# Performance work log

Hardware: AMD Instinct MI355X
Metric: run time of the kernel (lower is better)

Reference implementation:

```python
"""Hybrid interleaved linear-recurrent decoder: one inference step for a prompt group and a sample group.

Layer i uses token mixer (i mod 3): 0 = GLA (gated linear attention with low-rank gate, chunked),
1 = gated DeltaNet (short causal conv on q/k/v, per-head decay, chunked delta rule),
2 = S5 (groups of 16 channels, each driving a 64-dim complex diagonal state, associative scan, GLU).
Each mixer branch carries a SiLU gate path (Mamba-block style) and is the only sub-layer of its layer.
Residual update is DeepNorm post-norm: x <- LayerNorm(ALPHA_RES * x + branch(x)).

Inputs:
  x_prompt (BATCH, SEQ, D_MODEL), x_sample (DEC_BATCH, DEC_SEQ, D_MODEL)
  state_gla      (N_GLA, DEC_BATCH, GLA_HEADS, GLA_DK, GLA_DV)   GLA recurrent matrix state
  state_gdn      (N_GDN, DEC_BATCH, GDN_HEADS, GDN_DK, GDN_DV)   gated-delta matrix state
  state_gdn_conv (N_GDN, DEC_BATCH, GDN_CONV - 1, GDN_CONV_CH)   last pre-conv q/k/v rows
  state_s5_re, state_s5_im (N_S5, DEC_BATCH, S5_GROUPS, S5_STATE) complex S5 state
  then the weights, stacked over the layers that use each mixer.
Returns the tuple
  (y_prompt (BATCH, SEQ, D_MODEL), y_sample (DEC_BATCH, DEC_SEQ, D_MODEL),
   p_gla, p_gdn, p_gdn_conv, p_s5_re, p_s5_im,   prompt final states, leading dims (N_*, BATCH)
   s_gla, s_gdn, s_gdn_conv, s_s5_re, s_s5_im)   sample updated states, leading dims (N_*, DEC_BATCH)
"""
import math, functools
import jax, jax.numpy as jnp
from jax import lax

D_MODEL = 1024
BATCH = 8
SEQ = 2048
DEPTH = 4
DEC_BATCH = 128
DEC_SEQ = 8

N_MIXERS = 3
N_GLA = (DEPTH + 2) // 3
N_GDN = (DEPTH + 1) // 3
N_S5 = DEPTH // 3
ALPHA_RES = (2 * DEPTH) ** 0.25
BETA_INIT = (8 * DEPTH) ** -0.25
LN_EPS = 1e-5
NORM_EPS = 1e-6
CHUNK = 64

GLA_HEADS = 4
GLA_KW = D_MODEL // 2
GLA_VW = D_MODEL
GLA_DK = GLA_KW // GLA_HEADS
GLA_DV = GLA_VW // GLA_HEADS
GLA_LOWRANK = 16
GLA_TAU = 16.0
GLA_IN = 2 * GLA_KW + 2 * GLA_VW + GLA_LOWRANK

GDN_HEADS = 8
GDN_DK = 128
GDN_DV = 128
GDN_KW = GDN_HEADS * GDN_DK
GDN_VW = GDN_HEADS * GDN_DV
GDN_CONV = 4
GDN_CONV_CH = 2 * GDN_KW + GDN_VW
GDN_IN = GDN_CONV_CH + GDN_VW + 2 * GDN_HEADS

S5_WIDTH = D_MODEL
S5_GROUP = 16
S5_GROUPS = S5_WIDTH // S5_GROUP
S5_STATE = 64
S5_IN = 2 * S5_WIDTH

F32 = jnp.float32


def layer_norm(x, g, b):
    xf = x.astype(F32)
    mu = jnp.mean(xf, -1, keepdims=True)
    var = jnp.mean(jnp.square(xf - mu), -1, keepdims=True)
    return ((xf - mu) * lax.rsqrt(var + LN_EPS) * g.astype(F32) + b.astype(F32)).astype(x.dtype)


def rms_head(o, g):
    return o * lax.rsqrt(jnp.mean(jnp.square(o), -1, keepdims=True) + NORM_EPS) * g.astype(F32)


def l2_normalize(t):
    return t * lax.rsqrt(jnp.sum(jnp.square(t), -1, keepdims=True) + NORM_EPS)


def to_chunks(t, c):
    bt, L = t.shape[:2]
    t = t.reshape((bt, L // c, c) + t.shape[2:])
    return t.transpose((1, 0, 3, 2) + tuple(range(4, t.ndim)))


def from_chunks(t):
    n, bt, h, c, d = t.shape
    return t.transpose(1, 0, 3, 2, 4).reshape(bt, n * c, h, d)


def gla_chunked(q, k, v, log_a, s0):
    L = q.shape[1]
    c = math.gcd(L, CHUNK)
    q, k, v, log_a = (to_chunks(t, c) for t in (q, k, v, log_a))
    b = jnp.cumsum(log_a, axis=-2)
    q_dec = q * jnp.exp(b)
    k_inv = k * jnp.exp(-b)
    k_end = k * jnp.exp(b[..., -1:, :] - b)
    incl = jnp.tril(jnp.ones((c, c), bool))
    att = jnp.where(incl, jnp.einsum('nbhid,nbhjd->nbhij', q_dec, k_inv), 0.0)
    o_intra = jnp.einsum('nbhij,nbhjv->nbhiv', att, v)

    def step(s, inp):
        qd, ke, vv, bl = inp
        o_inter = jnp.einsum('bhid,bhdv->bhiv', qd, s)
        s = s * jnp.exp(bl)[..., None] + jnp.einsum('bhjd,bhjv->bhdv', ke, vv)
        return s, o_inter

    s, o_inter = lax.scan(step, s0, (q_dec, k_end, v, b[..., -1, :]))
    return from_chunks(o_intra + o_inter), s


def gdn_chunked(q, k, v, g, beta, s0):
    L = q.shape[1]
    c = math.gcd(L, CHUNK)
    q, k, v = (to_chunks(t, c) for t in (q, k, v))
    g, beta = to_chunks(g, c), to_chunks(beta, c)
    gc = jnp.cumsum(g, axis=-1)
    incl = jnp.tril(jnp.ones((c, c), bool))
    strict = jnp.tril(jnp.ones((c, c), bool), -1)
    decay = jnp.exp(jnp.where(incl, gc[..., :, None] - gc[..., None, :], -jnp.inf))
    kb = k * beta[..., None]
    a_mat = jnp.where(strict, jnp.einsum('nbhid,nbhjd->nbhij', kb, k) * decay, 0.0)
    lhs = a_mat + jnp.eye(c, dtype=a_mat.dtype)
    solve = functools.partial(lax.linalg.triangular_solve, left_side=True, lower=True, unit_diagonal=True)
    u = solve(lhs, v * beta[..., None])
    w = solve(lhs, kb * jnp.exp(gc)[..., None])
    att = jnp.einsum('nbhid,nbhjd->nbhij', q, k) * decay
    q_dec = q * jnp.exp(gc)[..., None]
    k_end = k * jnp.exp(gc[..., -1:] - gc)[..., None]
    g_end = jnp.exp(gc[..., -1])

    def step(s, inp):
        qd, ke, uu, ww, aa, ge = inp
        v_new = uu - jnp.einsum('bhcd,bhdv->bhcv', ww, s)
        o = jnp.einsum('bhcd,bhdv->bhcv', qd, s) + jnp.einsum('bhij,bhjv->bhiv', aa, v_new)
        s = s * ge[..., None, None] + jnp.einsum('bhcd,bhcv->bhdv', ke, v_new)
        return s, o

    s, o = lax.scan(step, s0, (q_dec, k_end, u, w, att, g_end))
    return from_chunks(o), s


def complex_affine_combine(e1, e2):
    a1r, a1i, b1r, b1i = e1
    a2r, a2i, b2r, b2i = e2
    return (a2r * a1r - a2i * a1i, a2r * a1i + a2i * a1r,
            a2r * b1r - a2i * b1i + b2r, a2r * b1i + a2i * b1r + b2i)


def gla_mixer(x, w_in, w_a2, b_a, norm_g, w_out, s0):
    bt, L, _ = x.shape
    h = jnp.einsum('bld,de->ble', x, w_in).astype(F32)
    q, k, v, r, lr = jnp.split(h, [GLA_KW, 2 * GLA_KW, 2 * GLA_KW + GLA_VW, 2 * GLA_KW + 2 * GLA_VW], axis=-1)
    log_a = jax.nn.log_sigmoid(jnp.einsum('blr,rk->blk', lr, w_a2.astype(F32)) + b_a.astype(F32)) / GLA_TAU
    heads = lambda t, d: t.reshape(bt, L, GLA_HEADS, d)
    o, s = gla_chunked(heads(q, GLA_DK) * GLA_DK ** -0.5, heads(k, GLA_DK), heads(v, GLA_DV),
                       heads(log_a, GLA_DK), s0.astype(F32))
    o = rms_head(o, norm_g) * jax.nn.silu(heads(r, GLA_DV))
    out = jnp.einsum('ble,ed->bld', o.reshape(bt, L, GLA_VW), w_out.astype(F32))
    return out.astype(x.dtype), s


def gdn_mixer(x, w_in, w_conv, a_log, dt_bias, norm_g, w_out, conv0, s0):
    bt, L, _ = x.shape
    h = jnp.einsum('bld,de->ble', x, w_in).astype(F32)
    qkv, z, a, b = jnp.split(h, [GDN_CONV_CH, GDN_CONV_CH + GDN_VW, GDN_CONV_CH + GDN_VW + GDN_HEADS], axis=-1)
    ext = jnp.concatenate([conv0.astype(F32), qkv], axis=1)
    wc = w_conv.astype(F32)
    conv = ext[:, 0:L] * wc[0]
    for t in range(1, GDN_CONV):
        conv = conv + ext[:, t:t + L] * wc[t]
    conv_new = ext[:, L:]
    qkv = jax.nn.silu(conv)
    q, k, v = jnp.split(qkv, [GDN_KW, 2 * GDN_KW], axis=-1)
    q = l2_normalize(q.reshape(bt, L, GDN_HEADS, GDN_DK)) * GDN_DK ** -0.5
    k = l2_normalize(k.reshape(bt, L, GDN_HEADS, GDN_DK))
    v = v.reshape(bt, L, GDN_HEADS, GDN_DV)
    g = -jnp.exp(a_log.astype(F32)) * jax.nn.softplus(a + dt_bias.astype(F32))
    beta = jax.nn.sigmoid(b)
    o, s = gdn_chunked(q, k, v, g, beta, s0.astype(F32))
    o = rms_head(o, norm_g) * jax.nn.silu(z.reshape(bt, L, GDN_HEADS, GDN_DV))
    out = jnp.einsum('ble,ed->bld', o.reshape(bt, L, GDN_VW), w_out.astype(F32))
    return out.astype(x.dtype), conv_new, s


def s5_mixer(x, w_in, lam_re, lam_im, log_dt, b_re, b_im, c_re, c_im, d, w_glu, b_glu, w_out, h0_re, h0_im):
    bt, L, _ = x.shape
    h = jnp.einsum('bld,de->ble', x, w_in).astype(F32)
    u, z = jnp.split(h, [S5_WIDTH], axis=-1)
    ug = u.reshape(bt, L, S5_GROUPS, S5_GROUP)
    lam_re, lam_im = lam_re.astype(F32), lam_im.astype(F32)
    dt = jnp.exp(log_dt.astype(F32))[:, None]
    mag = jnp.exp(lam_re * dt)
    ab_re, ab_im = mag * jnp.cos(lam_im * dt), mag * jnp.sin(lam_im * dt)
    den = jnp.square(lam_re) + jnp.square(lam_im)
    num_re = ab_re - 1.0
    coef_re = (num_re * lam_re + ab_im * lam_im) / den
    coef_im = (ab_im * lam_re - num_re * lam_im) / den
    br, bi = b_re.astype(F32), b_im.astype(F32)
    bb_re = coef_re[..., None] * br - coef_im[..., None] * bi
    bb_im = coef_re[..., None] * bi + coef_im[..., None] * br
    bu_re = jnp.einsum('gpc,blgc->blgp', bb_re, ug)
    bu_im = jnp.einsum('gpc,blgc->blgp', bb_im, ug)
    h0r, h0i = h0_re.astype(F32), h0_im.astype(F32)
    bu_re = bu_re.at[:, 0].add(ab_re * h0r - ab_im * h0i)
    bu_im = bu_im.at[:, 0].add(ab_re * h0i + ab_im * h0r)
    a_re = jnp.broadcast_to(ab_re, bu_re.shape)
    a_im = jnp.broadcast_to(ab_im, bu_im.shape)
    _, _, hs_re, hs_im = lax.associative_scan(complex_affine_combine, (a_re, a_im, bu_re, bu_im), axis=1)
    y = (jnp.einsum('gcp,blgp->blgc', c_re.astype(F32), hs_re)
         - jnp.einsum('gcp,blgp->blgc', c_im.astype(F32), hs_im) + d.astype(F32) * ug)
    y = jax.nn.gelu(y.reshape(bt, L, S5_WIDTH))
    y1, y2 = jnp.split(jnp.einsum('blw,wv->blv', y, w_glu.astype(F32)) + b_glu.astype(F32), 2, axis=-1)
    y = y1 * jax.nn.sigmoid(y2) * jax.nn.silu(z)
    out = jnp.einsum('blw,wd->bld', y, w_out.astype(F32))
    return out.astype(x.dtype), hs_re[:, -1], hs_im[:, -1]


def trunk(x, st_gla, st_gdn, st_conv, st_re, st_im, wts):
    out_gla, out_gdn, out_conv, out_re, out_im = [], [], [], [], []
    for i in range(DEPTH):
        j = i // N_MIXERS
        kind = i % N_MIXERS
        if kind == 0:
            f, s = gla_mixer(x, wts['gla_w_in'][j], wts['gla_w_a2'][j], wts['gla_b_a'][j],
                             wts['gla_norm_g'][j], wts['gla_w_out'][j], st_gla[j])
            out_gla.append(s)
        elif kind == 1:
            f, cv, s = gdn_mixer(x, wts['gdn_w_in'][j], wts['gdn_w_conv'][j], wts['gdn_a_log'][j],
                                 wts['gdn_dt_bias'][j], wts['gdn_norm_g'][j], wts['gdn_w_out'][j],
                                 st_conv[j], st_gdn[j])
            out_gdn.append(s)
            out_conv.append(cv)
        else:
            f, hr, hi = s5_mixer(x, wts['s5_w_in'][j], wts['s5_lam_re'][j], wts['s5_lam_im'][j],
                                 wts['s5_log_dt'][j], wts['s5_b_re'][j], wts['s5_b_im'][j],
                                 wts['s5_c_re'][j], wts['s5_c_im'][j], wts['s5_d'][j],
                                 wts['s5_w_glu'][j], wts['s5_b_glu'][j], wts['s5_w_out'][j],
                                 st_re[j], st_im[j])
            out_re.append(hr)
            out_im.append(hi)
        x = layer_norm(ALPHA_RES * x + f, wts['ln_g'][i], wts['ln_b'][i])
    return (x, jnp.stack(out_gla), jnp.stack(out_gdn), jnp.stack(out_conv),
            jnp.stack(out_re), jnp.stack(out_im))


def setup_inputs(seed: int = 0) -> dict:
    key = jax.random.key(seed)
    ks = iter(jax.random.split(key, 48))
    nrm = lambda shape, scale: jax.random.normal(next(ks), shape, F32) * scale
    uni = lambda shape, lo, hi: jax.random.uniform(next(ks), shape, F32, lo, hi)
    x_prompt = nrm((BATCH, SEQ, D_MODEL), 1.0)
    x_sample = nrm((DEC_BATCH, DEC_SEQ, D_MODEL), 1.0)
    state_gla = nrm((N_GLA, DEC_BATCH, GLA_HEADS, GLA_DK, GLA_DV), 0.1)
    state_gdn = nrm((N_GDN, DEC_BATCH, GDN_HEADS, GDN_DK, GDN_DV), 0.1)
    state_gdn_conv = nrm((N_GDN, DEC_BATCH, GDN_CONV - 1, GDN_CONV_CH), 1.0)
    state_s5_re = nrm((N_S5, DEC_BATCH, S5_GROUPS, S5_STATE), 0.5)
    state_s5_im = nrm((N_S5, DEC_BATCH, S5_GROUPS, S5_STATE), 0.5)
    ln_g = 1.0 + nrm((DEPTH, D_MODEL), 0.01)
    ln_b = nrm((DEPTH, D_MODEL), 0.01)
    gla_w_in = nrm((N_GLA, D_MODEL, GLA_IN), D_MODEL ** -0.5)
    gla_w_a2 = nrm((N_GLA, GLA_LOWRANK, GLA_KW), GLA_LOWRANK ** -0.5)
    gla_b_a = nrm((N_GLA, GLA_KW), 0.1)
    gla_norm_g = 1.0 + nrm((N_GLA, GLA_DV), 0.01)
    gla_w_out = nrm((N_GLA, GLA_VW, D_MODEL), GLA_VW ** -0.5 * BETA_INIT)
    gdn_w_in = nrm((N_GDN, D_MODEL, GDN_IN), D_MODEL ** -0.5)
    gdn_w_conv = nrm((N_GDN, GDN_CONV, GDN_CONV_CH), GDN_CONV ** -0.5)
    gdn_a_log = jnp.log(uni((N_GDN, GDN_HEADS), 1.0, 16.0))
    gdn_dt = jnp.exp(uni((N_GDN, GDN_HEADS), math.log(1e-3), math.log(1e-1)))
    gdn_dt_bias = gdn_dt + jnp.log(-jnp.expm1(-gdn_dt))
    gdn_norm_g = 1.0 + nrm((N_GDN, GDN_DV), 0.01)
    gdn_w_out = nrm((N_GDN, GDN_VW, D_MODEL), GDN_VW ** -0.5 * BETA_INIT)
    s5_w_in = nrm((N_S5, D_MODEL, S5_IN), D_MODEL ** -0.5)
    s5_lam_re = -0.5 + nrm((N_S5, S5_GROUPS, S5_STATE), 0.01)
    s5_lam_im = math.pi * jnp.arange(S5_STATE, dtype=F32) + nrm((N_S5, S5_GROUPS, S5_STATE), 0.01)
    s5_log_dt = uni((N_S5, S5_GROUPS), math.log(1e-3), math.log(1e-1))
    s5_b_re = nrm((N_S5, S5_GROUPS, S5_STATE, S5_GROUP), (2 * S5_GROUP) ** -0.5)
    s5_b_im = nrm((N_S5, S5_GROUPS, S5_STATE, S5_GROUP), (2 * S5_GROUP) ** -0.5)
    s5_c_re = nrm((N_S5, S5_GROUPS, S5_GROUP, S5_STATE), (2 * S5_STATE) ** -0.5)
    s5_c_im = nrm((N_S5, S5_GROUPS, S5_GROUP, S5_STATE), (2 * S5_STATE) ** -0.5)
    s5_d = nrm((N_S5, S5_GROUPS, S5_GROUP), 1.0)
    s5_w_glu = nrm((N_S5, S5_WIDTH, 2 * S5_WIDTH), S5_WIDTH ** -0.5)
    s5_b_glu = nrm((N_S5, 2 * S5_WIDTH), 0.01)
    s5_w_out = nrm((N_S5, S5_WIDTH, D_MODEL), S5_WIDTH ** -0.5 * BETA_INIT)
    return {'x_prompt': x_prompt, 'x_sample': x_sample,
            'state_gla': state_gla, 'state_gdn': state_gdn, 'state_gdn_conv': state_gdn_conv,
            'state_s5_re': state_s5_re, 'state_s5_im': state_s5_im,
            'ln_g': ln_g, 'ln_b': ln_b,
            'gla_w_in': gla_w_in, 'gla_w_a2': gla_w_a2, 'gla_b_a': gla_b_a,
            'gla_norm_g': gla_norm_g, 'gla_w_out': gla_w_out,
            'gdn_w_in': gdn_w_in, 'gdn_w_conv': gdn_w_conv, 'gdn_a_log': gdn_a_log,
            'gdn_dt_bias': gdn_dt_bias, 'gdn_norm_g': gdn_norm_g, 'gdn_w_out': gdn_w_out,
            's5_w_in': s5_w_in, 's5_lam_re': s5_lam_re, 's5_lam_im': s5_lam_im, 's5_log_dt': s5_log_dt,
            's5_b_re': s5_b_re, 's5_b_im': s5_b_im, 's5_c_re': s5_c_re, 's5_c_im': s5_c_im,
            's5_d': s5_d, 's5_w_glu': s5_w_glu, 's5_b_glu': s5_b_glu, 's5_w_out': s5_w_out}


def reference(x_prompt, x_sample, state_gla, state_gdn, state_gdn_conv, state_s5_re, state_s5_im,
              ln_g, ln_b, gla_w_in, gla_w_a2, gla_b_a, gla_norm_g, gla_w_out,
              gdn_w_in, gdn_w_conv, gdn_a_log, gdn_dt_bias, gdn_norm_g, gdn_w_out,
              s5_w_in, s5_lam_re, s5_lam_im, s5_log_dt, s5_b_re, s5_b_im, s5_c_re, s5_c_im,
              s5_d, s5_w_glu, s5_b_glu, s5_w_out):
    wts = dict(ln_g=ln_g, ln_b=ln_b,
               gla_w_in=gla_w_in, gla_w_a2=gla_w_a2, gla_b_a=gla_b_a, gla_norm_g=gla_norm_g,
               gla_w_out=gla_w_out,
               gdn_w_in=gdn_w_in, gdn_w_conv=gdn_w_conv, gdn_a_log=gdn_a_log, gdn_dt_bias=gdn_dt_bias,
               gdn_norm_g=gdn_norm_g, gdn_w_out=gdn_w_out,
               s5_w_in=s5_w_in, s5_lam_re=s5_lam_re, s5_lam_im=s5_lam_im, s5_log_dt=s5_log_dt,
               s5_b_re=s5_b_re, s5_b_im=s5_b_im, s5_c_re=s5_c_re, s5_c_im=s5_c_im, s5_d=s5_d,
               s5_w_glu=s5_w_glu, s5_b_glu=s5_b_glu, s5_w_out=s5_w_out)
    bp = x_prompt.shape[0]
    z_gla = jnp.zeros((N_GLA, bp, GLA_HEADS, GLA_DK, GLA_DV), F32)
    z_gdn = jnp.zeros((N_GDN, bp, GDN_HEADS, GDN_DK, GDN_DV), F32)
    z_conv = jnp.zeros((N_GDN, bp, GDN_CONV - 1, GDN_CONV_CH), F32)
    z_s5 = jnp.zeros((N_S5, bp, S5_GROUPS, S5_STATE), F32)
    y_prompt, p_gla, p_gdn, p_gdn_conv, p_s5_re, p_s5_im = trunk(
        x_prompt, z_gla, z_gdn, z_conv, z_s5, z_s5, wts)
    y_sample, s_gla, s_gdn, s_gdn_conv, s_s5_re, s_s5_im = trunk(
        x_sample, state_gla, state_gdn, state_gdn_conv, state_s5_re, state_s5_im, wts)
    return (y_prompt, y_sample, p_gla, p_gdn, p_gdn_conv, p_s5_re, p_s5_im,
            s_gla, s_gdn, s_gdn_conv, s_s5_re, s_s5_im)
```

## Files before the change

kernel.hip:

```cpp
#include <hip/hip_runtime.h>
#include <cstdio>
#include <cstdint>

#define LAS __attribute__((address_space(3)))
#define GAS __attribute__((address_space(1)))
typedef _Float16 f16;
typedef _Float16 h8 __attribute__((ext_vector_type(8)));
typedef _Float16 h4 __attribute__((ext_vector_type(4)));
typedef _Float16 h2 __attribute__((ext_vector_type(2)));
typedef float f32x2 __attribute__((ext_vector_type(2)));
typedef float f32x4 __attribute__((ext_vector_type(4)));
typedef float f32x16 __attribute__((ext_vector_type(16)));
typedef unsigned u32x2 __attribute__((ext_vector_type(2)));
typedef unsigned u32x4 __attribute__((ext_vector_type(4)));
#define DI __device__ __forceinline__
#define MFMA16(a, b, c) __builtin_amdgcn_mfma_f32_16x16x32_f16((a), (b), (c), 0, 0, 0)
#define MFMA32(a, b, c) __builtin_amdgcn_mfma_f32_32x32x16_f16((a), (b), (c), 0, 0, 0)
#define LDS_WAIT() asm volatile("s_waitcnt lgkmcnt(0)" ::: "memory")
#define VM_WAIT() asm volatile("s_waitcnt vmcnt(0)" ::: "memory")

DI unsigned pkh(float lo, float hi) { h2 v; v.x = (f16)lo; v.y = (f16)hi; return __builtin_bit_cast(unsigned, v); }
DI h8 cat44(h4 a, h4 b) { return __builtin_shufflevector(a, b, 0, 1, 2, 3, 4, 5, 6, 7); }
DI float sigmoidf_(float x) { return 1.0f / (1.0f + __expf(-x)); }
DI float siluf_(float x) { return x / (1.0f + __expf(-x)); }

namespace pg8 {
constexpr int BM = 256, BK = 64, HALF = 128, HTB = HALF * BK * 2, STAGE_BYTES = 8 * HTB, NXCD = 8, WGM = 8;
__host__ __device__ __forceinline__ int lds_byte(int r, int c) { const int st = (r >> 4) * 2 + (c >> 5), rr = r & 15, cc = c & 31, ob = rr * 64 + cc * 2; return st * 1024 + (ob ^ (((ob >> 9) & 1) << 5)); }
__host__ __device__ __forceinline__ void stage_rc(int b, int& R, int& C) { const int st = b / 1024, sb = b % 1024, swz = sb ^ (((sb >> 9) & 1) << 5); R = (st >> 1) * 16 + swz / 64; C = (st & 1) * 32 + (swz % 64) / 2; }
__host__ __device__ __forceinline__ int perm32(int rho) { const int n = rho >> 4, i = rho & 15; return 8 * (i >> 2) + 4 * n + (i & 3); }

struct Unit { int pm, pn; };
struct Gemm { const f16* A; const f16* Bt; int M, N, K; };

struct StaticOrder {
    int nM, nN, nwg, G, c;
    __host__ __device__ void init(int M, int N, int G_, int c_) { nM = M / BM; nN = N / BM; nwg = nM * nN; G = G_; c = c_; }
    __host__ __device__ bool next(int i, Unit& u) const {
        const long L = (long)i * G + c; if (L >= nwg) return false;
        int wgid = (int)L; { const int q = nwg / NXCD, r = nwg % NXCD, xcd = wgid % NXCD, off = wgid / NXCD; wgid = (xcd < r ? xcd * (q + 1) : r * (q + 1) + (xcd - r) * q) + off; }
        const int nig = WGM * nN, gid = wgid / nig, fm = gid * WGM, gsz = (nM - fm) < WGM ? (nM - fm) : WGM;
        u.pm = fm + ((wgid % nig) % gsz); u.pn = (wgid % nig) / gsz; return true;
    }
    __device__ __forceinline__ void a_ready(const Unit&) const {}
    __device__ __forceinline__ void done(const Unit&) const {}
};

struct EpiF16 {
    static constexpr bool PERM = true, AFTER_DRAIN = false;
    f16* O; int ldc;
    __device__ __forceinline__ void operator()(const f32x4 (&acc)[2][2][4][2], const Unit& u, int wr, int wc, int fr, int fq) const {
        const int row0 = u.pm * BM + wr * 64 + fr, col0 = u.pn * BM + wc * 32 + 8 * fq;
#pragma unroll
        for (int ai = 0; ai < 2; ++ai)
#pragma unroll
            for (int m = 0; m < 4; ++m) { f16* rowp = O + (size_t)(row0 + ai * HALF + m * 16) * ldc + col0;
#pragma unroll
                for (int bj = 0; bj < 2; ++bj) { const f32x4 v0 = acc[ai][bj][m][0], v1 = acc[ai][bj][m][1];
                    u32x4 w; w.x = pkh(v0[0], v0[1]); w.y = pkh(v0[2], v0[3]); w.z = pkh(v1[0], v1[1]); w.w = pkh(v1[2], v1[3]);
                    *(u32x4*)(rowp + bj * HALF) = w; } }
    }
};
struct EpiF32 {
    static constexpr bool PERM = false, AFTER_DRAIN = false;
    float* C; int ldc;
    __device__ __forceinline__ void operator()(const f32x4 (&acc)[2][2][4][2], const Unit& u, int wr, int wc, int fr, int fq) const {
        const int row0 = u.pm * BM + wr * 64 + fr, col0 = u.pn * BM + wc * 32 + 4 * fq;
#pragma unroll
        for (int ai = 0; ai < 2; ++ai)
#pragma unroll
            for (int m = 0; m < 4; ++m) { float* rowp = C + (size_t)(row0 + ai * HALF + m * 16) * ldc + col0;
#pragma unroll
                for (int bj = 0; bj < 2; ++bj)
#pragma unroll
                    for (int n = 0; n < 2; ++n) *(f32x4*)(rowp + bj * HALF + n * 16) = acc[ai][bj][m][n]; }
    }
};
struct EpiGlu {
    static constexpr bool PERM = true, AFTER_DRAIN = false;
    f16* O; const f16* Z; int ldz; const float* bias;
    __device__ __forceinline__ void operator()(const f32x4 (&acc)[2][2][4][2], const Unit& u, int wr, int wc, int fr, int fq) const {
        const int row0 = u.pm * BM + wr * 64 + fr, col0 = u.pn * HALF + wc * 32 + 8 * fq;
        const f32x4 b10 = *(const f32x4*)(bias + col0), b11 = *(const f32x4*)(bias + col0 + 4), b20 = *(const f32x4*)(bias + 1024 + col0), b21 = *(const f32x4*)(bias + 1024 + col0 + 4);
#pragma unroll
        for (int ai = 0; ai < 2; ++ai)
#pragma unroll
            for (int m = 0; m < 4; ++m) { const int row = row0 + ai * HALF + m * 16;
                const h8 z = *(const h8*)(Z + (size_t)row * ldz + col0);
                const f32x4 y10 = acc[ai][0][m][0] + b10, y11 = acc[ai][0][m][1] + b11, y20 = acc[ai][1][m][0] + b20, y21 = acc[ai][1][m][1] + b21;
                float o[8];
#pragma unroll
                for (int i = 0; i < 4; ++i) { o[i] = y10[i] * sigmoidf_(y20[i]) * siluf_((float)z[i]); o[4 + i] = y11[i] * sigmoidf_(y21[i]) * siluf_((float)z[4 + i]); }
                u32x4 w; w.x = pkh(o[0], o[1]); w.y = pkh(o[2], o[3]); w.z = pkh(o[4], o[5]); w.w = pkh(o[6], o[7]);
                *(u32x4*)(O + (size_t)row * 1024 + col0) = w; }
    }
};

template <class Epi, class Sched, bool ALIGN_EPI = false, bool SP2 = false>
__device__ __forceinline__ void gemm_phase(LAS unsigned char* lds, const Gemm g, const Sched& S, const Epi& E, const int tid) {
    const int wid = __builtin_amdgcn_readfirstlane(tid >> 6), lane = tid & 63, wr = wid >> 2, wc = wid & 3, fr = lane & 15, fq = lane >> 4;
    const int K = g.K, nt = K / BK;
    unsigned voffA[2], voffB[2];
#pragma unroll
    for (int i = 0; i < 2; ++i) { int R, C; stage_rc(tid * 16 + i * 8192, R, C); const int Rb = Epi::PERM ? ((R & ~31) + perm32(R & 31)) : R;
        voffA[i] = (unsigned)(R * K + C) * 2u; voffB[i] = (unsigned)(Rb * K + C) * 2u; }
    const size_t kstep = (size_t)(BK * 2);
    const size_t hstep = (size_t)HALF * K * 2;
    const size_t tstep = 2 * hstep;
    const unsigned ldsw = (unsigned)wid * 1024u;
    const int aoff = lds_byte(wr * 64 + fr, fq * 8), boff = lds_byte(wc * 32 + fr, fq * 8);
#define PG8_SA(b, h) (((b) * 2 + (h)) * HTB)
#define PG8_SB(b, h) ((4 + (b) * 2 + (h)) * HTB)
#define PG8_STAGE(bufoff, gbase, voff) do { _Pragma("unroll") for (int _i = 0; _i < 2; ++_i) \
        __builtin_amdgcn_global_load_lds((const unsigned*)((const char*)(gbase) + (voff)[_i]), (LAS unsigned*)(lds + (bufoff) + ldsw + _i * 8192), 16, 0, 0); } while (0)
#define PG8_LDA(dst, b, h) do { _Pragma("unroll") for (int m = 0; m < 4; ++m) _Pragma("unroll") for (int k = 0; k < 2; ++k) dst[m][k] = *(const LAS h8*)(lds + PG8_SA(b, h) + aoff + m * 2048 + k * 1024); } while (0)
#define PG8_LDB(dst, b, h) do { _Pragma("unroll") for (int n = 0; n < 2; ++n) _Pragma("unroll") for (int k = 0; k < 2; ++k) dst[n][k] = *(const LAS h8*)(lds + PG8_SB(b, h) + boff + n * 2048 + k * 1024); } while (0)
#define PG8_MMA(ai, bj, At, Bt) do { __builtin_amdgcn_s_setprio(1); _Pragma("unroll") for (int m = 0; m < 4; ++m) _Pragma("unroll") for (int n = 0; n < 2; ++n) _Pragma("unroll") for (int k = 0; k < 2; ++k) \
        acc[ai][bj][m][n] = __builtin_amdgcn_mfma_f32_16x16x32_f16(Bt[n][k], At[m][k], acc[ai][bj][m][n], 0, 0, 0); __builtin_amdgcn_s_setprio(0); } while (0)
#define PG8_WAIT_V(n) asm volatile("s_waitcnt vmcnt(" #n ")" ::: "memory")
#define PG8_WAIT_L(n) asm volatile("s_waitcnt lgkmcnt(" #n ")" ::: "memory")
#define PG8_BAR __builtin_amdgcn_s_barrier()
#define PG8_SCHED __builtin_amdgcn_sched_barrier(0)
    Unit cur, nxt; int ui = 0;
    if (!S.next(0, cur)) return;
    f32x4 acc[2][2][4][2];
#pragma unroll
    for (int a = 0; a < 2; ++a)
#pragma unroll
        for (int b = 0; b < 2; ++b)
#pragma unroll
            for (int m = 0; m < 4; ++m)
#pragma unroll
                for (int n = 0; n < 2; ++n) acc[a][b][m][n] = (f32x4){0.f, 0.f, 0.f, 0.f};
    h8 At[4][2], B0[2][2], B1[2][2];
    const char* cA = (const char*)g.A + (size_t)cur.pm * tstep; const char* cB = (const char*)g.Bt + (size_t)cur.pn * tstep;
    S.a_ready(cur);
    if constexpr (SP2) {
        PG8_STAGE(PG8_SB(0, 0), cB, voffB); PG8_STAGE(PG8_SB(0, 1), cB + hstep, voffB); PG8_STAGE(PG8_SA(0, 0), cA, voffA); PG8_STAGE(PG8_SA(0, 1), cA + hstep, voffA);
        if (wr == 1) PG8_BAR;
        PG8_WAIT_V(2); PG8_BAR;
        PG8_STAGE(PG8_SB(1, 0), cB + kstep, voffB); PG8_STAGE(PG8_SA(1, 0), cA + kstep, voffA); PG8_STAGE(PG8_SB(1, 1), cB + hstep + kstep, voffB);
        PG8_WAIT_V(6); PG8_BAR;
    } else {
        PG8_STAGE(PG8_SB(0, 0), cB, voffB); PG8_STAGE(PG8_SA(0, 0), cA, voffA); PG8_STAGE(PG8_SB(0, 1), cB + hstep, voffB); PG8_STAGE(PG8_SA(0, 1), cA + hstep, voffA);
        if (wr == 1) PG8_BAR;
        PG8_WAIT_V(4); PG8_BAR;
        PG8_STAGE(PG8_SB(1, 0), cB + kstep, voffB); PG8_STAGE(PG8_SA(1, 0), cA + kstep, voffA); PG8_STAGE(PG8_SB(1, 1), cB + hstep + kstep, voffB);
        PG8_WAIT_V(6); PG8_BAR;
    }
    for (;;) {
        const bool has_next = S.next(ui + 1, nxt);
        const char* nA = has_next ? (const char*)g.A + (size_t)nxt.pm * tstep : cA; const char* nB = has_next ? (const char*)g.Bt + (size_t)nxt.pn * tstep : cB;
        for (int t = 0; t < nt; t += 2) {
            const bool last = (t == nt - 2);
            const char* a1 = cA + (size_t)(t + 1) * kstep;
            const char* a2 = last ? nA : cA + (size_t)(t + 2) * kstep; const char* b2 = last ? nB : cB + (size_t)(t + 2) * kstep;
            const char* a3 = a2 + kstep; const char* b3 = b2 + kstep;
            if (last && has_next) S.a_ready(nxt);
            if constexpr (SP2) {
            PG8_LDB(B0, 0, 0); PG8_LDB(B1, 0, 1); PG8_SCHED; PG8_LDA(At, 0, 0); PG8_STAGE(PG8_SA(1, 1), a1 + hstep, voffA);
            PG8_WAIT_V(8); PG8_WAIT_L(0); PG8_BAR; PG8_MMA(0, 0, At, B0); PG8_MMA(0, 1, At, B1); PG8_BAR; PG8_SCHED;
            PG8_LDA(At, 0, 1); PG8_STAGE(PG8_SB(0, 0), b2, voffB); PG8_STAGE(PG8_SB(0, 1), b2 + hstep, voffB); PG8_STAGE(PG8_SA(0, 0), a2, voffA);
            PG8_WAIT_V(8); PG8_WAIT_L(0); PG8_BAR; PG8_MMA(1, 0, At, B0); PG8_MMA(1, 1, At, B1); PG8_BAR; PG8_SCHED;
            PG8_LDB(B0, 1, 0); PG8_LDB(B1, 1, 1); PG8_SCHED; PG8_LDA(At, 1, 0); PG8_STAGE(PG8_SA(0, 1), a2 + hstep, voffA);
            PG8_WAIT_V(8); PG8_WAIT_L(0); PG8_BAR; PG8_MMA(0, 0, At, B0); PG8_MMA(0, 1, At, B1); PG8_BAR; PG8_SCHED;
            PG8_LDA(At, 1, 1); PG8_STAGE(PG8_SB(1, 0), b3, voffB); PG8_STAGE(PG8_SB(1, 1), b3 + hstep, voffB); PG8_STAGE(PG8_SA(1, 0), a3, voffA);
            PG8_WAIT_V(8); PG8_WAIT_L(0); PG8_BAR; PG8_MMA(1, 0, At, B0); PG8_MMA(1, 1, At, B1); PG8_BAR; PG8_SCHED;
            } else {
            PG8_LDB(B0, 0, 0); PG8_SCHED; PG8_LDA(At, 0, 0); PG8_STAGE(PG8_SA(1, 1), a1 + hstep, voffA);
            PG8_WAIT_L(8); PG8_BAR; PG8_WAIT_L(0); PG8_MMA(0, 0, At, B0); PG8_BAR; PG8_SCHED;
            PG8_LDB(B1, 0, 1); PG8_STAGE(PG8_SB(0, 0), b2, voffB);
            PG8_BAR; PG8_WAIT_L(0); PG8_MMA(0, 1, At, B1); PG8_BAR;
            PG8_LDA(At, 0, 1); PG8_STAGE(PG8_SA(0, 0), a2, voffA);
            PG8_BAR; PG8_WAIT_L(0); PG8_MMA(1, 0, At, B0); PG8_BAR; PG8_SCHED;
            PG8_STAGE(PG8_SB(0, 1), b2 + hstep, voffB);
            PG8_WAIT_V(6); PG8_BAR; PG8_MMA(1, 1, At, B1); PG8_BAR;
            PG8_LDB(B0, 1, 0); PG8_SCHED; PG8_LDA(At, 1, 0); PG8_STAGE(PG8_SA(0, 1), a2 + hstep, voffA);
            PG8_WAIT_L(8); PG8_BAR; PG8_WAIT_L(0); PG8_MMA(0, 0, At, B0); PG8_BAR; PG8_SCHED;
            PG8_LDB(B1, 1, 1); PG8_STAGE(PG8_SB(1, 0), b3, voffB);
            PG8_BAR; PG8_WAIT_L(0); PG8_MMA(0, 1, At, B1); PG8_BAR;
            PG8_LDA(At, 1, 1); PG8_STAGE(PG8_SA(1, 0), a3, voffA);
            PG8_BAR; PG8_WAIT_L(0); PG8_MMA(1, 0, At, B0); PG8_BAR; PG8_SCHED;
            PG8_STAGE(PG8_SB(1, 1), b3 + hstep, voffB);
            PG8_WAIT_V(6); PG8_BAR; PG8_MMA(1, 1, At, B1); PG8_BAR;
            }
        }
        if constexpr (ALIGN_EPI) { if (wr == 0) PG8_BAR; }
        if constexpr (!Epi::AFTER_DRAIN) { E(acc, cur, wr, wc, fr, fq); S.done(cur); }
        if (!has_next) break;
#pragma unroll
        for (int a = 0; a < 2; ++a)
#pragma unroll
            for (int b = 0; b < 2; ++b)
#pragma unroll
                for (int m = 0; m < 4; ++m)
#pragma unroll
                    for (int n = 0; n < 2; ++n) acc[a][b][m][n] = (f32x4){0.f, 0.f, 0.f, 0.f};
        cur = nxt; cA = nA; cB = nB; ++ui;
        if constexpr (ALIGN_EPI) { if (wr == 1) PG8_BAR; }
    }
    PG8_WAIT_V(0);
    if constexpr (!ALIGN_EPI) { if (wr == 0) PG8_BAR; }
    PG8_BAR;
#undef PG8_SA
#undef PG8_SB
#undef PG8_STAGE
#undef PG8_LDA
#undef PG8_LDB
#undef PG8_MMA
#undef PG8_WAIT_V
#undef PG8_WAIT_L
#undef PG8_BAR
#undef PG8_SCHED
}
}

constexpr int NWAVES = 8, NTHR = 512;
constexpr int DM = 1024;
constexpr int MP = 8 * 2048, MS = 128 * 8, M = MP + MS;
constexpr int GLA_LD = 3328, GDN_LD = 4352, S5_LD = 2048;
constexpr int GLA_IN = 3088, GDN_IN = 4112;
constexpr float ALPHA_RES = 1.681792830507429f;
constexpr float LN_EPS = 1e-5f, NORM_EPS = 1e-6f;

constexpr size_t O_YP = 0, O_YS = O_YP + (size_t)MP * DM, O_PGLA = O_YS + (size_t)MS * DM, O_PGDN = O_PGLA + 2ull * 8 * 4 * 128 * 256, O_PCONV = O_PGDN + 8ull * 8 * 128 * 128,
                 O_PS5R = O_PCONV + 8ull * 3 * 3072, O_PS5I = O_PS5R + 8ull * 64 * 64, O_SGLA = O_PS5I + 8ull * 64 * 64, O_SGDN = O_SGLA + 2ull * 128 * 4 * 128 * 256,
                 O_SCONV = O_SGDN + 128ull * 8 * 128 * 128, O_SS5R = O_SCONV + 128ull * 3 * 3072, O_SS5I = O_SS5R + 128ull * 64 * 64, O_END = O_SS5I + 128ull * 64 * 64;

constexpr size_t MiB = 1u << 20;
constexpr size_t WS_CTL = 0, CTL_ZERO_BYTES = 64 * 1024;
constexpr size_t SZ_WGLAIN = (size_t)GLA_LD * 1024 * 2, SZ_W1K = 1024ull * 1024 * 2, SZ_WGDNIN = (size_t)GDN_LD * 1024 * 2, SZ_W2K = 2048ull * 1024 * 2;
constexpr size_t WS_WGLAIN = 1 * MiB, WS_WGLAOUT = WS_WGLAIN + 2 * SZ_WGLAIN, WS_WGDNIN = WS_WGLAOUT + 2 * SZ_W1K, WS_WGDNOUT = WS_WGDNIN + SZ_WGDNIN,
                 WS_WS5IN = WS_WGDNOUT + SZ_W1K, WS_WS5GLU = WS_WS5IN + SZ_W2K, WS_WS5OUT = WS_WS5GLU + SZ_W2K, WS_WEND = WS_WS5OUT + SZ_W1K;
constexpr size_t WS_X16 = 41 * MiB;
constexpr size_t WS_H = WS_X16 + 34 * MiB;
constexpr size_t WS_OG = WS_H + 145 * MiB;
constexpr size_t WS_CHK = WS_OG + 34 * MiB;
constexpr size_t WS_F = WS_CHK, WS_YG = WS_CHK + 128 * MiB;
constexpr size_t WS_END = WS_CHK + 238 * MiB;
static_assert(WS_WEND <= WS_X16 && WS_END <= 512 * MiB, "d_ws map");
static_assert((size_t)M * 1024 * 2 <= 34 * MiB && (size_t)M * GDN_LD * 2 <= 145 * MiB && (size_t)M * 1024 * 4 <= 128 * MiB, "d_ws sizes");
constexpr int CW_BAR = 1024;

constexpr int GA_ATT = 0, GA_QD = 9216, GA_KET = GA_QD + 17408, GA_VT = GA_KET + 18432, GA_EBL = GA_VT + 36864, GLA_CHK = GA_EBL + 512;
constexpr int GD_ATT = 0, GD_QD = 9216, GD_NW = GD_QD + 17408, GD_KET = GD_NW + 17408, GD_UT = GD_KET + 18432, GD_GE = GD_UT + 18432, GDN_CHK = GD_GE + 64;
static_assert(GLA_CHK % 16 == 0 && GDN_CHK % 16 == 0, "chunk blocks are copied in 16-byte pieces");
static_assert((size_t)1536 * GLA_CHK <= 238 * MiB && (size_t)3072 * GDN_CHK <= 238 * MiB, "chunk area");

constexpr int LDS_BYTES = 163840;
constexpr int LDSCTL_OFF = LDS_BYTES - 256;

#define XB_TMO      128
#define XB_XCNT(j)  (256  + 64 * (j))
#define XB_XSUB(j)  (1280 + 64 * (j))
#define XB_XGEN(j)  (2304 + 64 * (j))
#define XB_TOP      3328
#define XB_TOPGEN   3392
#define XCD_BAR_WORDS 3456
#define XB_SPIN_CAP (1u << 18)
static_assert((CW_BAR + XCD_BAR_WORDS) * 4 <= (int)CTL_ZERO_BYTES, "barrier words inside the memset region");
__device__ __forceinline__ unsigned xb_ld(unsigned* p)              { return __hip_atomic_load(p, __ATOMIC_RELAXED, __HIP_MEMORY_SCOPE_AGENT); }
__device__ __forceinline__ unsigned xb_add(unsigned* p, unsigned v) { return __hip_atomic_fetch_add(p, v, __ATOMIC_RELAXED, __HIP_MEMORY_SCOPE_AGENT); }
__device__ __forceinline__ unsigned xb_xcc_id() { return (unsigned)__builtin_amdgcn_s_getreg((3 << 11) | 20) & 0xFu; }
#define XB_SPIN(cond, bar) do { unsigned _sp = 0; while (cond) { __builtin_amdgcn_s_sleep(1); \
    if ((++_sp & 255u) == 0u) { if (xb_ld(&(bar)[XB_TMO])) break; if (_sp > XB_SPIN_CAP) { atomicAdd(&(bar)[XB_TMO], 1u); break; } } } } while (0)
struct XcdBarrier { unsigned* bar; unsigned x; volatile LAS unsigned* st; };
__device__ __forceinline__ XcdBarrier xcd_barrier_post(unsigned* bar, volatile LAS unsigned* st) {
    XcdBarrier b; b.bar = bar; b.x = xb_xcc_id(); b.st = st;
    if (threadIdx.x == 0) (void)xb_add(&bar[XB_XCNT(b.x)], 1u);
    return b;
}
__device__ __forceinline__ void xcd_barrier_complete(unsigned* bar, unsigned x, unsigned& nloc, unsigned& nx) {
    const unsigned G = gridDim.x * gridDim.y * gridDim.z;
    unsigned sum, cnt, mine, sp = 0u;
    for (;;) {
        sum = 0u; cnt = 0u; mine = 0u;
#pragma unroll
        for (unsigned j = 0; j < 16; ++j) { const unsigned c = xb_ld(&bar[XB_XCNT(j)]); sum += c; cnt += (c > 0u) ? 1u : 0u; mine = (j == x) ? c : mine; }
        if (sum == G) break;
        __builtin_amdgcn_s_sleep(1);
        if ((++sp & 255u) == 0u) { if (xb_ld(&bar[XB_TMO])) break; if (sp > XB_SPIN_CAP) { atomicAdd(&bar[XB_TMO], 1u); break; } }
    }
    nloc = mine > 0u ? mine : 1u; nx = cnt > 0u ? cnt : 1u;
}
__device__ __forceinline__ void xcd_barrier(const XcdBarrier& b) {
    asm volatile("s_waitcnt vmcnt(0)" ::: "memory");
    __syncthreads();
    if (threadIdx.x == 0) {
        unsigned* bar = b.bar;
        __builtin_amdgcn_s_waitcnt(0);
        unsigned nloc = b.st[0], nx = b.st[1];
        if (nloc == 0u) { xcd_barrier_complete(bar, b.x, nloc, nx); b.st[0] = nloc; b.st[1] = nx; }
        const unsigned old = xb_add(&bar[XB_XSUB(b.x)], 1u);
        const unsigned gen = old / nloc;
        if (old + 1u == (gen + 1u) * nloc) {
            __builtin_amdgcn_fence(__ATOMIC_RELEASE, "agent");
            asm volatile("s_waitcnt vmcnt(0)" ::: "memory");
            const unsigned og = xb_add(&bar[XB_TOP], 1u);
            const unsigned tg = og / nx;
            if (og + 1u == (tg + 1u) * nx) xb_add(&bar[XB_TOPGEN], 1u);
            else XB_SPIN(xb_ld(&bar[XB_TOPGEN]) == tg, bar);
            __builtin_amdgcn_fence(__ATOMIC_ACQUIRE, "agent");
            xb_add(&bar[XB_XGEN(b.x)], 1u);
            asm volatile("s_waitcnt vmcnt(0)" ::: "memory");
        } else {
            XB_SPIN(xb_ld(&bar[XB_XGEN(b.x)]) == gen, bar);
            __builtin_amdgcn_fence(__ATOMIC_ACQUIRE, "agent");
            asm volatile("s_waitcnt vmcnt(0)" ::: "memory");
        }
    }
    __syncthreads();
}

struct Args { const float* in[32]; float* out; unsigned char* ws; int ph_lo, ph_hi; };
enum { I_XP = 0, I_XS, I_SGLA, I_SGDN, I_SCONV, I_SS5R, I_SS5I, I_LNG, I_LNB, I_GLA_WIN, I_GLA_WA2, I_GLA_BA, I_GLA_NG, I_GLA_WOUT,
       I_GDN_WIN, I_GDN_WCONV, I_GDN_ALOG, I_GDN_DTB, I_GDN_NG, I_GDN_WOUT, I_S5_WIN, I_S5_LRE, I_S5_LIM, I_S5_LDT, I_S5_BRE, I_S5_BIM, I_S5_CRE, I_S5_CIM,
       I_S5_D, I_S5_WGLU, I_S5_BGLU, I_S5_WOUT };
struct Frame {
    LAS unsigned char* lds;
    int tid, lane, wave, G, bid;
    const Args* a;
    unsigned char* ws; float* out;
};
DI float wave_sum(float v) {
#pragma unroll
    for (int o = 1; o < 64; o <<= 1) v += __shfl_xor(v, o);
    return v;
}

DI void p0_transpose_item(const float* W, int N, f16* WT, LAS float* scr, int item, int nblk, int lane, int glu) {
    const int kb = item / nblk, nb = item % nblk, k0 = 64 * kb, n0 = 32 * nb;
    const int nn = n0 + (lane & 31);
#pragma unroll 8
    for (int i = 0; i < 32; ++i) { const int kk = 2 * i + (lane >> 5); scr[kk * 33 + (lane & 31)] = (nn < N) ? W[(size_t)(k0 + kk) * N + nn] : 0.f; }
    LDS_WAIT(); asm volatile("" ::: "memory");
    const int c = lane & 7;
#pragma unroll
    for (int j = 0; j < 4; ++j) { const int n = (lane >> 3) + 8 * j; const LAS float* s = scr + (8 * c) * 33 + n;
        u32x4 o; o.x = pkh(s[0 * 33], s[1 * 33]); o.y = pkh(s[2 * 33], s[3 * 33]); o.z = pkh(s[4 * 33], s[5 * 33]); o.w = pkh(s[6 * 33], s[7 * 33]);
        int row = n0 + n;
        if (glu) { const int jj = row & 1023; row = 256 * (jj >> 7) + (row >= 1024 ? 128 : 0) + (jj & 127); }
        *(GAS u32x4*)(WT + (size_t)row * 1024 + k0 + 8 * c) = o; }
    LDS_WAIT(); asm volatile("" ::: "memory");
}
DI void p0_prologue(Frame& F) {
    LAS float* scr = (LAS float*)(F.lds + F.wave * 16384);
    const int gw = F.bid * NWAVES + F.wave, NGW = F.G * NWAVES;
    const Args& A = *F.a;
    constexpr int NB_GLA = GLA_LD / 32, NB_GDN = GDN_LD / 32;
    constexpr int I0 = 16 * NB_GLA, I1 = 16 * 32, I2 = 16 * NB_GDN, I3 = 16 * 64;
    constexpr int NITEMS = 2 * I0 + 2 * I1 + I2 + I1 + I3 + I3 + I1;
    for (int it = gw; it < NITEMS; it += NGW) {
        int r = it;
        if (r < 2 * I0) { const int j = r / I0; p0_transpose_item(A.in[I_GLA_WIN] + (size_t)j * 1024 * GLA_IN, GLA_IN, (f16*)(F.ws + WS_WGLAIN + j * SZ_WGLAIN), scr, r % I0, NB_GLA, F.lane, 0); continue; } r -= 2 * I0;
        if (r < 2 * I1) { const int j = r / I1; p0_transpose_item(A.in[I_GLA_WOUT] + (size_t)j * 1024 * 1024, 1024, (f16*)(F.ws + WS_WGLAOUT + j * SZ_W1K), scr, r % I1, 32, F.lane, 0); continue; } r -= 2 * I1;
        if (r < I2) { p0_transpose_item(A.in[I_GDN_WIN], GDN_IN, (f16*)(F.ws + WS_WGDNIN), scr, r, NB_GDN, F.lane, 0); continue; } r -= I2;
        if (r < I1) { p0_transpose_item(A.in[I_GDN_WOUT], 1024, (f16*)(F.ws + WS_WGDNOUT), scr, r, 32, F.lane, 0); continue; } r -= I1;
        if (r < I3) { p0_transpose_item(A.in[I_S5_WIN], 2048, (f16*)(F.ws + WS_WS5IN), scr, r, 64, F.lane, 0); continue; } r -= I3;
        if (r < I3) { p0_transpose_item(A.in[I_S5_WGLU], 2048, (f16*)(F.ws + WS_WS5GLU), scr, r, 64, F.lane, 1); continue; } r -= I3;
        p0_transpose_item(A.in[I_S5_WOUT], 1024, (f16*)(F.ws + WS_WS5OUT), scr, r, 32, F.lane, 0);
    }
    f16* X16 = (f16*)(F.ws + WS_X16);
    for (int m = gw; m < M; m += NGW) {
        const float* xr = (m < MP) ? A.in[I_XP] + (size_t)m * DM : A.in[I_XS] + (size_t)(m - MP) * DM;
        const GAS f32x4* x4 = (const GAS f32x4*)xr + F.lane;
        GAS u32x2* o8 = (GAS u32x2*)(X16 + (size_t)m * DM) + F.lane;
#pragma unroll
        for (int j = 0; j < 4; ++j) { const f32x4 v = x4[64 * j]; u32x2 o; o.x = pkh(v.x, v.y); o.y = pkh(v.z, v.w); o8[64 * j] = o; }
    }
}

DI void ln_phase(Frame& F, int layer, bool final_out) {
    const int gw = F.bid * NWAVES + F.wave, NGW = F.G * NWAVES;
    f16* X16 = (f16*)(F.ws + WS_X16); const float* Fb = (const float*)(F.ws + WS_F);
    const float* g = F.a->in[I_LNG] + layer * DM; const float* bb = F.a->in[I_LNB] + layer * DM;
    f32x4 gv[4], bv[4];
#pragma unroll
    for (int j = 0; j < 4; ++j) { gv[j] = *(const f32x4*)(g + 4 * F.lane + 256 * j); bv[j] = *(const f32x4*)(bb + 4 * F.lane + 256 * j); }
    for (int m = gw; m < M; m += NGW) {
        f32x4 v[4]; float s = 0.f;
#pragma unroll
        for (int j = 0; j < 4; ++j) { const f32x4 f = *(const GAS f32x4*)(Fb + (size_t)m * DM + 4 * F.lane + 256 * j); const h4 x = *(const GAS h4*)(X16 + (size_t)m * DM + 4 * F.lane + 256 * j);
            v[j].x = ALPHA_RES * (float)x.x + f.x; v[j].y = ALPHA_RES * (float)x.y + f.y; v[j].z = ALPHA_RES * (float)x.z + f.z; v[j].w = ALPHA_RES * (float)x.w + f.w;
            s += (v[j].x + v[j].y) + (v[j].z + v[j].w); }
        const float mean = wave_sum(s) * (1.f / DM); float s2 = 0.f;
#pragma unroll
        for (int j = 0; j < 4; ++j) { v[j] = v[j] - mean; s2 += (v[j].x * v[j].x + v[j].y * v[j].y) + (v[j].z * v[j].z + v[j].w * v[j].w); }
        const float rstd = 1.f / sqrtf(wave_sum(s2) * (1.f / DM) + LN_EPS);
#pragma unroll
        for (int j = 0; j < 4; ++j) { const f32x4 o = v[j] * rstd * gv[j] + bv[j];
            if (final_out) *(GAS f32x4*)(F.out + (size_t)m * DM + 4 * F.lane + 256 * j) = o;
            else { u32x2 w; w.x = pkh(o.x, o.y); w.y = pkh(o.z, o.w); *(GAS u32x2*)(X16 + (size_t)m * DM + 4 * F.lane + 256 * j) = w; } }
    }
}

DI void gla_pre_item(Frame& F, int j, int item) {
    LAS unsigned char* L = F.lds;
    LAS f16* ATT = (LAS f16*)(L + GA_ATT); LAS f16* QD = (LAS f16*)(L + GA_QD); LAS f16* KET = (LAS f16*)(L + GA_KET); LAS f16* VT = (LAS f16*)(L + GA_VT); LAS float* EBL = (LAS float*)(L + GA_EBL);
    LAS f16* KI = (LAS f16*)(L + GLA_CHK); LAS float* LR = (LAS float*)(L + GLA_CHK + 17408); LAS float* WA2 = LR + 1024; LAS float* PSUM = WA2 + 2048; LAS float* BC = PSUM + 512;
    int row0, nvalid, h;
    if (item < 1024) { const int b = item >> 7, n = (item >> 2) & 31; h = item & 3; row0 = b * 2048 + n * 64; nvalid = 64; }
    else { const int s = item - 1024; h = s & 3; row0 = MP + (s >> 2) * 8; nvalid = 8; }
    const f16* Hb = (const f16*)(F.ws + WS_H) + (size_t)row0 * GLA_LD;
    const float* wa2 = F.a->in[I_GLA_WA2] + (size_t)j * 16 * 512; const float* ba = F.a->in[I_GLA_BA] + j * 512;
    int tid = F.tid; asm volatile("" : "+v"(tid));
    for (int idx = tid; idx < 1024; idx += NTHR) { const int t = idx >> 4, r = idx & 15; LR[idx] = (t < nvalid) ? (float)Hb[(size_t)t * GLA_LD + 3072 + r] : 0.f; }
    for (int idx = tid; idx < 2048; idx += NTHR) { const int r = idx >> 7, d = idx & 127; WA2[idx] = wa2[r * 512 + h * 128 + d]; }
    __syncthreads();
    const int d = tid & 127, tq = tid >> 7;
    {
        float wreg[16];
#pragma unroll
        for (int r = 0; r < 16; ++r) wreg[r] = WA2[r * 128 + d];
        const float bad = ba[h * 128 + d];
        float run = 0.f;
#pragma unroll 2
        for (int i = 0; i < 16; ++i) { const int t = tq * 16 + i; float x = bad;
#pragma unroll
            for (int r = 0; r < 16; ++r) x += LR[t * 16 + r] * wreg[r];
            const float ls = fminf(x, 0.f) - __logf(1.f + __expf(-fabsf(x)));
            run += (t < nvalid) ? ls * (1.f / 16.f) : 0.f; BC[t * 128 + d] = run; }
        PSUM[tq * 128 + d] = run;
    }
    __syncthreads();
    float pre = 0.f, tot = 0.f;
#pragma unroll
    for (int q = 0; q < 4; ++q) { const float p = PSUM[q * 128 + d]; tot += p; pre += (q < tq) ? p : 0.f; }
    {
        const f16* hq = Hb + (size_t)(tq * 16) * GLA_LD + h * 128 + d;
#pragma unroll 2
        for (int i = 0; i < 16; ++i) { const int t = tq * 16 + i; const float b = pre + BC[t * 128 + d]; const bool ok = t < nvalid;
            const float q = ok ? (float)hq[0] : 0.f, k = ok ? (float)hq[512] : 0.f; hq += GLA_LD;
            QD[t * 136 + d] = (f16)(q * 0.08838834764831845f * __expf(b)); KI[t * 136 + d] = (f16)(k * __expf(-b)); KET[d * 72 + t] = (f16)(k * __expf(tot - b)); }
        if (tq == 0) EBL[d] = __expf(tot);
    }
    {
        const int c = tid & 255, th = tid >> 8; const f16* hv = Hb + (size_t)(th * 32) * GLA_LD + 1024 + h * 256 + c;
#pragma unroll 1
        for (int g8 = 0; g8 < 4; ++g8) { h8 vv;
#pragma unroll
            for (int e = 0; e < 8; ++e) { const int t = th * 32 + g8 * 8 + e; vv[e] = (t < nvalid) ? hv[0] : (f16)0.f; hv += GLA_LD; }
            *(LAS h8*)(VT + c * 72 + th * 32 + 8 * g8) = vv; }
    }
    __syncthreads();
    {
        const int lane = tid & 63, fr = lane & 15, fq = lane >> 4;
#pragma unroll
        for (int tl = 0; tl < 2; ++tl) { const int tile = 2 * F.wave + tl, ti = tile >> 2, tj = tile & 3; f32x4 acc = {0.f, 0.f, 0.f, 0.f};
#pragma unroll
            for (int kk = 0; kk < 4; ++kk) { const h8 a = *(const LAS h8*)(QD + (ti * 16 + fr) * 136 + kk * 32 + 8 * fq), b = *(const LAS h8*)(KI + (tj * 16 + fr) * 136 + kk * 32 + 8 * fq); acc = MFMA16(a, b, acc); }
#pragma unroll
            for (int r = 0; r < 4; ++r) { const int i = ti * 16 + 4 * fq + r, jj = tj * 16 + fr; ATT[i * 72 + jj] = (f16)((jj <= i) ? acc[r] : 0.f); } }
    }
    __syncthreads();
    GAS u32x4* dst = (GAS u32x4*)(F.ws + WS_CHK + (size_t)item * GLA_CHK);
    for (int idx = tid; idx < GLA_CHK / 16; idx += NTHR) dst[idx] = ((const LAS u32x4*)L)[idx];
    __syncthreads();
}

constexpr int GA_OT = GLA_CHK;
DI void gla_scan_seq(Frame& F, int j, int h, int blk0, int bstride, int nchunks, int row0, int nvalid, const float* S0, float* Sout) {
    LAS unsigned char* L = F.lds;
    const LAS f16* ATT = (const LAS f16*)(L + GA_ATT); const LAS f16* QD = (const LAS f16*)(L + GA_QD); const LAS f16* KET = (const LAS f16*)(L + GA_KET); const LAS f16* VT = (const LAS f16*)(L + GA_VT); const LAS float* EBL = (const LAS float*)(L + GA_EBL);
    LAS f16* OT = (LAS f16*)(L + GA_OT);
    const f16* Hb = (const f16*)(F.ws + WS_H); f16* OG = (f16*)(F.ws + WS_OG);
    const float* gnp = F.a->in[I_GLA_NG] + j * 256;
    f32x16 S[4];
    {
        const int lane = F.lane, l31 = lane & 31, hh = lane >> 5, c = 32 * F.wave + l31;
#pragma unroll
        for (int dt = 0; dt < 4; ++dt)
#pragma unroll
            for (int r = 0; r < 16; ++r) { const int d = 32 * dt + (r & 3) + 8 * (r >> 2) + 4 * hh; S[dt][r] = S0 ? S0[(size_t)d * 256 + c] : 0.f; }
    }
#pragma unroll 1
    for (int n = 0; n < nchunks; ++n) {
        int tid = F.tid; asm volatile("" : "+v"(tid));
        const int lane = tid & 63, w = F.wave, l31 = lane & 31, hh = lane >> 5, c = 32 * w + l31;
        const GAS u32x4* src = (const GAS u32x4*)(F.ws + WS_CHK + (size_t)(blk0 + n * bstride) * GLA_CHK);
        for (int idx = tid; idx < GLA_CHK / 16; idx += NTHR) ((LAS u32x4*)L)[idx] = src[idx];
        __syncthreads();
        f32x16 o[2];
#pragma unroll
        for (int it = 0; it < 2; ++it)
#pragma unroll
            for (int r = 0; r < 16; ++r) o[it][r] = 0.f;
#pragma unroll
        for (int dt = 0; dt < 4; ++dt)
#pragma unroll
            for (int s = 0; s < 2; ++s) { h8 sb;
#pragma unroll
                for (int e = 0; e < 8; ++e) sb[e] = (f16)S[dt][8 * s + e];
#pragma unroll
                for (int it = 0; it < 2; ++it) { const LAS f16* p = QD + (32 * it + l31) * 136 + 32 * dt + 16 * s + 4 * hh;
                    const h8 a = cat44(*(const LAS h4*)p, *(const LAS h4*)(p + 8)); o[it] = MFMA32(a, sb, o[it]); } }
        h8 vb[4];
#pragma unroll
        for (int ks = 0; ks < 4; ++ks) vb[ks] = *(const LAS h8*)(VT + c * 72 + 16 * ks + 8 * hh);
#pragma unroll
        for (int ks = 0; ks < 4; ++ks)
#pragma unroll
            for (int it = 0; it < 2; ++it) { const h8 a = *(const LAS h8*)(ATT + (32 * it + l31) * 72 + 16 * ks + 8 * hh); o[it] = MFMA32(a, vb[ks], o[it]); }
#pragma unroll
        for (int it = 0; it < 2; ++it)
#pragma unroll
            for (int r = 0; r < 16; ++r) OT[(32 * it + (r & 3) + 8 * (r >> 2) + 4 * hh) * 264 + c] = (f16)o[it][r];
#pragma unroll
        for (int dt = 0; dt < 4; ++dt) {
#pragma unroll
            for (int r = 0; r < 16; ++r) S[dt][r] *= EBL[32 * dt + (r & 3) + 8 * (r >> 2) + 4 * hh];
#pragma unroll
            for (int ks = 0; ks < 4; ++ks) { const h8 a = *(const LAS h8*)(KET + (32 * dt + l31) * 72 + 16 * ks + 8 * hh); S[dt] = MFMA32(a, vb[ks], S[dt]); } }
        __syncthreads();
        {
            const int t = tid >> 3, c0 = (tid & 7) * 32;
            h8 ov[4]; float ss = 0.f;
#pragma unroll
            for (int i = 0; i < 4; ++i) { ov[i] = *(const LAS h8*)(OT + t * 264 + c0 + 8 * i);
#pragma unroll
                for (int e = 0; e < 8; ++e) { const float v = (float)ov[i][e]; ss += v * v; } }
            ss += __shfl_xor(ss, 1); ss += __shfl_xor(ss, 2); ss += __shfl_xor(ss, 4);
            const float rstd = 1.f / sqrtf(ss * (1.f / 256.f) + NORM_EPS);
            if (t < nvalid) { const size_t row = (size_t)row0 + n * 64 + t;
#pragma unroll
                for (int i = 0; i < 4; ++i) { const h8 rr = *(const GAS h8*)(Hb + row * GLA_LD + 2048 + h * 256 + c0 + 8 * i);
                    const f32x4 g0 = *(const f32x4*)(gnp + c0 + 8 * i), g1 = *(const f32x4*)(gnp + c0 + 8 * i + 4);
                    float ov_[8];
#pragma unroll
                    for (int e = 0; e < 8; ++e) ov_[e] = (float)ov[i][e] * rstd * (e < 4 ? g0[e] : g1[e - 4]) * siluf_((float)rr[e]);
                    u32x4 wv; wv.x = pkh(ov_[0], ov_[1]); wv.y = pkh(ov_[2], ov_[3]); wv.z = pkh(ov_[4], ov_[5]); wv.w = pkh(ov_[6], ov_[7]);
                    *(GAS u32x4*)(OG + row * DM + h * 256 + c0 + 8 * i) = wv; } }
        }
        __syncthreads();
    }
    {
        const int lane = F.lane, l31 = lane & 31, hh = lane >> 5, c = 32 * F.wave + l31;
#pragma unroll
        for (int dt = 0; dt < 4; ++dt)
#pragma unroll
            for (int r = 0; r < 16; ++r) { const int d = 32 * dt + (r & 3) + 8 * (r >> 2) + 4 * hh; Sout[(size_t)d * 256 + c] = S[dt][r]; }
    }
}
DI void gla_pre_phase(Frame& F, int j) { for (int it = F.bid; it < 1536; it += F.G) gla_pre_item(F, j, it); }
DI void gla_scan_phase(Frame& F, int j) {
    const float* S0all = F.a->in[I_SGLA] + (size_t)j * 128 * 4 * 128 * 256;
    float* pout = F.out + O_PGLA + (size_t)j * 8 * 4 * 128 * 256; float* sout = F.out + O_SGLA + (size_t)j * 128 * 4 * 128 * 256;
    if (F.bid < 32 && F.bid < F.G) { const int b = F.bid >> 2, h = F.bid & 3; gla_scan_seq(F, j, h, b * 128 + h, 4, 32, b * 2048, 64, nullptr, pout + (size_t)(b * 4 + h) * 128 * 256); }
    const int first = (F.G > 64) ? 32 : 0, nw = F.G - first;
    if (F.bid >= first) for (int s = F.bid - first; s < 512; s += nw) { const int b = s >> 2, h = s & 3;
        gla_scan_seq(F, j, h, 1024 + s, 0, 1, MP + b * 8, 8, S0all + (size_t)s * 128 * 256, sout + (size_t)s * 128 * 256); }
}

constexpr int GD_KN = GDN_CHK, GD_QN = GD_KN + 18432, GD_AMAT = GD_QN + 18432, GD_P = GD_AMAT + 64 * 68 * 4, GD_TM = GD_P + 4096, GD_SC = GD_TM + 9216;
static_assert(GD_SC + 1024 <= LDSCTL_OFF, "GDN pre-phase LDS");
DI float softplusf_(float x) { return fmaxf(x, 0.f) + __logf(1.f + __expf(-fabsf(x))); }

DI void gdn_pre_item(Frame& F, int item) {
    LAS unsigned char* L = F.lds;
    LAS f16* ATT = (LAS f16*)(L + GD_ATT); LAS f16* QD = (LAS f16*)(L + GD_QD); LAS f16* NW = (LAS f16*)(L + GD_NW); LAS f16* KET = (LAS f16*)(L + GD_KET); LAS f16* UT = (LAS f16*)(L + GD_UT);
    LAS float* GEp = (LAS float*)(L + GD_GE);
    LAS f16* KN = (LAS f16*)(L + GD_KN); LAS f16* QN = (LAS f16*)(L + GD_QN); LAS f16* R2T = KN; LAS f16* R1T = QN;
    LAS float* AMAT = (LAS float*)(L + GD_AMAT); LAS float* TI = (LAS float*)(L + GD_UT); LAS float* P = (LAS float*)(L + GD_P); LAS f16* TM = (LAS f16*)(L + GD_TM);
    LAS float* Gs = (LAS float*)(L + GD_SC); LAS float* BETA = Gs + 64; LAS float* GC = Gs + 128; LAS float* SB2 = Gs + 192;
    int row0, nvalid, h, first, bs = 0;
    if (item < 2048) { const int b = item >> 8, n = (item >> 3) & 31; h = item & 7; row0 = b * 2048 + n * 64; nvalid = 64; first = (n == 0); }
    else { const int s = item - 2048; h = s & 7; bs = s >> 3; row0 = MP + bs * 8; nvalid = 8; first = 2; }
    const f16* Hb = (const f16*)(F.ws + WS_H) + (size_t)row0 * GDN_LD;
    const float* wconv = F.a->in[I_GDN_WCONV]; const float* conv0 = F.a->in[I_SCONV] + (size_t)bs * 3 * 3072;
    int tid = F.tid; asm volatile("" : "+v"(tid));
    const int t = tid >> 3, dseg = tid & 7, d0 = dseg * 16;
    const int lane = tid & 63, fr = lane & 15, fq = lane >> 4;
    float qv[16], kv[16], vv[16];
    {
#pragma unroll
        for (int X = 0; X < 3; ++X) {
            const int col = X * 1024 + h * 128 + d0;
            float acc[16];
#pragma unroll
            for (int e = 0; e < 16; ++e) acc[e] = 0.f;
            if (t < nvalid) {
#pragma unroll
            for (int i = 0; i < 4; ++i) { const int tp = t - 3 + i;
                float xr[16];
                if (tp >= 0 || first == 0) { const h8 a = *(const GAS h8*)(Hb + (ptrdiff_t)tp * GDN_LD + col), b = *(const GAS h8*)(Hb + (ptrdiff_t)tp * GDN_LD + col + 8);
#pragma unroll
                    for (int e = 0; e < 8; ++e) { xr[e] = (float)a[e]; xr[8 + e] = (float)b[e]; } }
                else if (first == 2) {
#pragma unroll
                    for (int e = 0; e < 16; ++e) xr[e] = conv0[(size_t)(3 + tp) * 3072 + col + e]; }
                else {
#pragma unroll
                    for (int e = 0; e < 16; ++e) xr[e] = 0.f; }
#pragma unroll
                for (int e = 0; e < 16; ++e) acc[e] += wconv[(size_t)i * 3072 + col + e] * xr[e];
                asm volatile("" ::: "memory"); }
            }
            const bool ok = t < nvalid;
#pragma unroll
            for (int e = 0; e < 16; ++e) { const float s = ok ? siluf_(acc[e]) : 0.f; if (X == 0) qv[e] = s; else if (X == 1) kv[e] = s; else vv[e] = s; }
        }
        float sq = 0.f, sk = 0.f;
#pragma unroll
        for (int e = 0; e < 16; ++e) { sq += qv[e] * qv[e]; sk += kv[e] * kv[e]; }
        sq += __shfl_xor(sq, 1); sq += __shfl_xor(sq, 2); sq += __shfl_xor(sq, 4);
        sk += __shfl_xor(sk, 1); sk += __shfl_xor(sk, 2); sk += __shfl_xor(sk, 4);
        const float rq = 0.08838834764831845f / sqrtf(sq + NORM_EPS), rk = 1.f / sqrtf(sk + NORM_EPS);
        u32x4 pq[2], pk[2];
#pragma unroll
        for (int e = 0; e < 16; ++e) { qv[e] *= rq; kv[e] *= rk; }
#pragma unroll
        for (int e = 0; e < 4; ++e) { pq[0][e] = pkh(qv[2 * e], qv[2 * e + 1]); pq[1][e] = pkh(qv[8 + 2 * e], qv[8 + 2 * e + 1]); pk[0][e] = pkh(kv[2 * e], kv[2 * e + 1]); pk[1][e] = pkh(kv[8 + 2 * e], kv[8 + 2 * e + 1]); }
        *(LAS u32x4*)(QN + t * 136 + d0) = pq[0]; *(LAS u32x4*)(QN + t * 136 + d0 + 8) = pq[1];
        *(LAS u32x4*)(KN + t * 136 + d0) = pk[0]; *(LAS u32x4*)(KN + t * 136 + d0 + 8) = pk[1];
        if (dseg == 0) { float g = 0.f, be = 0.f;
            if (t < nvalid) { const float a = (float)Hb[(size_t)t * GDN_LD + 4096 + h], bb = (float)Hb[(size_t)t * GDN_LD + 4104 + h];
                g = -__expf(F.a->in[I_GDN_ALOG][h]) * softplusf_(a + F.a->in[I_GDN_DTB][h]); be = sigmoidf_(bb); }
            Gs[t] = g; BETA[t] = be; }
    }
    __syncthreads();
    if (tid < 64) { float v = Gs[tid];
#pragma unroll
        for (int o = 1; o < 64; o <<= 1) { const float u = __shfl_up(v, o); if (tid >= o) v += u; }
        GC[tid] = v; SB2[tid] = BETA[tid] * __expf(v);
        if (tid == 63) GEp[0] = __expf(v); }
    __syncthreads();
    {
#pragma unroll
        for (int tl = 0; tl < 2; ++tl) { const int tile = 2 * F.wave + tl, ti = tile >> 2, tj = tile & 3; f32x4 akk = {0.f, 0.f, 0.f, 0.f}, aqk = {0.f, 0.f, 0.f, 0.f};
#pragma unroll
            for (int kk = 0; kk < 4; ++kk) { const h8 b = *(const LAS h8*)(KN + (tj * 16 + fr) * 136 + kk * 32 + 8 * fq);
                const h8 a1 = *(const LAS h8*)(KN + (ti * 16 + fr) * 136 + kk * 32 + 8 * fq), a2 = *(const LAS h8*)(QN + (ti * 16 + fr) * 136 + kk * 32 + 8 * fq);
                akk = MFMA16(a1, b, akk); aqk = MFMA16(a2, b, aqk); }
#pragma unroll
            for (int r = 0; r < 4; ++r) { const int i = ti * 16 + 4 * fq + r, jj = tj * 16 + fr; const float dec = (jj <= i) ? __expf(GC[i] - GC[jj]) : 0.f;
                AMAT[i * 68 + jj] = (jj < i) ? BETA[i] * akk[r] * dec : 0.f; ATT[i * 72 + jj] = (f16)(aqk[r] * dec); } }
        const float eg = __expf(GC[t]), ee = __expf(GC[63] - GC[t]);
        u32x4 pq[2];
#pragma unroll
        for (int e = 0; e < 4; ++e) { pq[0][e] = pkh(qv[2 * e] * eg, qv[2 * e + 1] * eg); pq[1][e] = pkh(qv[8 + 2 * e] * eg, qv[8 + 2 * e + 1] * eg); }
        *(LAS u32x4*)(QD + t * 136 + d0) = pq[0]; *(LAS u32x4*)(QD + t * 136 + d0 + 8) = pq[1];
#pragma unroll
        for (int e = 0; e < 16; ++e) KET[(d0 + e) * 72 + t] = (f16)(kv[e] * ee);
    }
    __syncthreads();
    {
        const float b1 = BETA[t], b2 = SB2[t];
#pragma unroll
        for (int e = 0; e < 16; ++e) { R1T[(d0 + e) * 72 + t] = (f16)(b1 * vv[e]); R2T[(d0 + e) * 72 + t] = (f16)(b2 * kv[e]); }
        if (tid < 64) {
            const int bI = tid >> 4, cc = tid & 15; float x[16];
#pragma unroll
            for (int i = 0; i < 16; ++i) { float acc = (i == cc) ? 1.f : 0.f;
#pragma unroll
                for (int jj = 0; jj < i; ++jj) acc -= AMAT[(16 * bI + i) * 68 + 16 * bI + jj] * x[jj];
                x[i] = acc; }
#pragma unroll
            for (int i = 0; i < 16; ++i) TI[(16 * bI + i) * 68 + 16 * bI + cc] = x[i];
        }
    }
    __syncthreads();
    {
        const int pr = tid >> 8, i = (tid >> 4) & 15, cc = tid & 15, rb = 32 * pr; float acc = 0.f;
#pragma unroll
        for (int k = 0; k < 16; ++k) acc += AMAT[(rb + 16 + i) * 68 + rb + k] * TI[(rb + k) * 68 + rb + cc];
        P[pr * 256 + i * 16 + cc] = acc;
        __syncthreads();
        float q = 0.f;
#pragma unroll
        for (int k = 0; k < 16; ++k) q -= TI[(rb + 16 + i) * 68 + rb + 16 + k] * P[pr * 256 + k * 16 + cc];
        TI[(rb + 16 + i) * 68 + rb + cc] = q;
    }
    __syncthreads();
    {
        const int i = tid >> 4, c2 = (tid & 15) * 2;
        float a0 = 0.f, a1 = 0.f;
#pragma unroll 8
        for (int k = 0; k < 32; ++k) { const float a = AMAT[(32 + i) * 68 + k]; a0 += (k >= c2) ? a * TI[k * 68 + c2] : 0.f; a1 += (k >= c2 + 1) ? a * TI[k * 68 + c2 + 1] : 0.f; }
        P[i * 32 + c2] = a0; P[i * 32 + c2 + 1] = a1;
        __syncthreads();
        float q0 = 0.f, q1 = 0.f;
#pragma unroll 8
        for (int k = 0; k < 32; ++k) { const float tv = (k <= i) ? TI[(32 + i) * 68 + 32 + k] : 0.f; q0 -= tv * P[k * 32 + c2]; q1 -= tv * P[k * 32 + c2 + 1]; }
        TI[(32 + i) * 68 + c2] = q0; TI[(32 + i) * 68 + c2 + 1] = q1;
    }
    __syncthreads();
    for (int idx = tid; idx < 4096; idx += NTHR) { const int i = idx >> 6, jj = idx & 63; TM[i * 72 + jj] = (f16)((jj <= i) ? TI[i * 68 + jj] : 0.f); }
    __syncthreads();
    {
#pragma unroll
        for (int cl = 0; cl < 2; ++cl) { const int ct = 2 * F.wave + cl; const bool isw = ct >= 8; const LAS f16* RT = isw ? R2T : R1T; const int cb = (ct & 7) * 16;
            h8 bf[2];
#pragma unroll
            for (int k2 = 0; k2 < 2; ++k2) bf[k2] = *(const LAS h8*)(RT + (cb + fr) * 72 + 32 * k2 + 8 * fq);
#pragma unroll
            for (int tt = 0; tt < 4; ++tt) { f32x4 acc = {0.f, 0.f, 0.f, 0.f};
#pragma unroll
                for (int k2 = 0; k2 < 2; ++k2) { const h8 a = *(const LAS h8*)(TM + (16 * tt + fr) * 72 + 32 * k2 + 8 * fq); acc = MFMA16(a, bf[k2], acc); }
                if (!isw) { u32x2 o; o.x = pkh(acc[0], acc[1]); o.y = pkh(acc[2], acc[3]); *(LAS u32x2*)(UT + (cb + fr) * 72 + 16 * tt + 4 * fq) = o; }
                else {
#pragma unroll
                    for (int r = 0; r < 4; ++r) NW[(16 * tt + 4 * fq + r) * 136 + cb + fr] = (f16)(-acc[r]); } } }
    }
    __syncthreads();
    GAS u32x4* dst = (GAS u32x4*)(F.ws + WS_CHK + (size_t)item * GDN_CHK);
    for (int idx = tid; idx < GDN_CHK / 16; idx += NTHR) dst[idx] = ((const LAS u32x4*)L)[idx];
    __syncthreads();
}

constexpr int GD_OT = GDN_CHK;
DI void gdn_scan_seq(Frame& F, int h, int blk0, int bstride, int nchunks, int row0, int nvalid, const float* S0, float* Sout) {
    LAS unsigned char* L = F.lds;
    const LAS f16* ATT = (const LAS f16*)(L + GD_ATT); const LAS f16* QD = (const LAS f16*)(L + GD_QD); const LAS f16* NW = (const LAS f16*)(L + GD_NW); const LAS f16* KET = (const LAS f16*)(L + GD_KET); const LAS f16* UT = (const LAS f16*)(L + GD_UT);
    const LAS float* GEp = (const LAS float*)(L + GD_GE);
    LAS f16* OT = (LAS f16*)(L + GD_OT);
    const f16* Hb = (const f16*)(F.ws + WS_H); f16* OG = (f16*)(F.ws + WS_OG);
    const float* gnp = F.a->in[I_GDN_NG];
    f32x4 S[8];
    {
        const int lane = F.lane, fr = lane & 15, fq = lane >> 4, c = 16 * F.wave + fr;
#pragma unroll
        for (int dt = 0; dt < 8; ++dt)
#pragma unroll
            for (int r = 0; r < 4; ++r) { const int d = 16 * dt + 4 * fq + r; S[dt][r] = S0 ? S0[(size_t)d * 128 + c] : 0.f; }
    }
#pragma unroll 1
    for (int n = 0; n < nchunks; ++n) {
        int tid = F.tid; asm volatile("" : "+v"(tid));
        const int lane = tid & 63, w = F.wave, fr = lane & 15, fq = lane >> 4, c = 16 * w + fr;
        const GAS u32x4* src = (const GAS u32x4*)(F.ws + WS_CHK + (size_t)(blk0 + n * bstride) * GDN_CHK);
        for (int idx = tid; idx < GDN_CHK / 16; idx += NTHR) ((LAS u32x4*)L)[idx] = src[idx];
        __syncthreads();
        const float ge = GEp[0];
        h8 sb[4];
#pragma unroll
        for (int ks = 0; ks < 4; ++ks)
#pragma unroll
            for (int e = 0; e < 4; ++e) { sb[ks][e] = (f16)S[2 * ks][e]; sb[ks][4 + e] = (f16)S[2 * ks + 1][e]; }
        f32x4 vn[4], o[4];
#pragma unroll
        for (int tt = 0; tt < 4; ++tt) { const h4 u = *(const LAS h4*)(UT + c * 72 + 16 * tt + 4 * fq);
            vn[tt] = (f32x4){(float)u[0], (float)u[1], (float)u[2], (float)u[3]}; o[tt] = (f32x4){0.f, 0.f, 0.f, 0.f};
#pragma unroll
            for (int ks = 0; ks < 4; ++ks) { const LAS f16* p = NW + (16 * tt + fr) * 136 + 32 * ks + 4 * fq; const LAS f16* q = QD + (16 * tt + fr) * 136 + 32 * ks + 4 * fq;
                vn[tt] = MFMA16(cat44(*(const LAS h4*)p, *(const LAS h4*)(p + 16)), sb[ks], vn[tt]);
                o[tt] = MFMA16(cat44(*(const LAS h4*)q, *(const LAS h4*)(q + 16)), sb[ks], o[tt]); } }
        h8 vb[2];
#pragma unroll
        for (int k2 = 0; k2 < 2; ++k2)
#pragma unroll
            for (int e = 0; e < 4; ++e) { vb[k2][e] = (f16)vn[2 * k2][e]; vb[k2][4 + e] = (f16)vn[2 * k2 + 1][e]; }
#pragma unroll
        for (int tt = 0; tt < 4; ++tt)
#pragma unroll
            for (int k2 = 0; k2 < 2; ++k2) { const LAS f16* p = ATT + (16 * tt + fr) * 72 + 32 * k2 + 4 * fq; o[tt] = MFMA16(cat44(*(const LAS h4*)p, *(const LAS h4*)(p + 16)), vb[k2], o[tt]); }
#pragma unroll
        for (int tt = 0; tt < 4; ++tt)
#pragma unroll
            for (int r = 0; r < 4; ++r) OT[(16 * tt + 4 * fq + r) * 136 + c] = (f16)o[tt][r];
#pragma unroll
        for (int dt = 0; dt < 8; ++dt) { S[dt] = S[dt] * ge;
#pragma unroll
            for (int k2 = 0; k2 < 2; ++k2) { const LAS f16* p = KET + (16 * dt + fr) * 72 + 32 * k2 + 4 * fq; S[dt] = MFMA16(cat44(*(const LAS h4*)p, *(const LAS h4*)(p + 16)), vb[k2], S[dt]); } }
        __syncthreads();
        {
            const int t = tid >> 3, c0 = (tid & 7) * 16;
            h8 ov[2]; float ss = 0.f;
#pragma unroll
            for (int i = 0; i < 2; ++i) { ov[i] = *(const LAS h8*)(OT + t * 136 + c0 + 8 * i);
#pragma unroll
                for (int e = 0; e < 8; ++e) { const float v = (float)ov[i][e]; ss += v * v; } }
            ss += __shfl_xor(ss, 1); ss += __shfl_xor(ss, 2); ss += __shfl_xor(ss, 4);
            const float rstd = 1.f / sqrtf(ss * (1.f / 128.f) + NORM_EPS);
            if (t < nvalid) { const size_t row = (size_t)row0 + n * 64 + t;
#pragma unroll
                for (int i = 0; i < 2; ++i) { const h8 zz = *(const GAS h8*)(Hb + row * GDN_LD + 3072 + h * 128 + c0 + 8 * i);
                    const f32x4 g0 = *(const f32x4*)(gnp + c0 + 8 * i), g1 = *(const f32x4*)(gnp + c0 + 8 * i + 4);
                    float ov_[8];
#pragma unroll
                    for (int e = 0; e < 8; ++e) ov_[e] = (float)ov[i][e] * rstd * (e < 4 ? g0[e] : g1[e - 4]) * siluf_((float)zz[e]);
                    u32x4 wv; wv.x = pkh(ov_[0], ov_[1]); wv.y = pkh(ov_[2], ov_[3]); wv.z = pkh(ov_[4], ov_[5]); wv.w = pkh(ov_[6], ov_[7]);
                    *(GAS u32x4*)(OG + row * DM + h * 128 + c0 + 8 * i) = wv; } }
        }
        __syncthreads();
    }
    {
        const int lane = F.lane, fr = lane & 15, fq = lane >> 4, c = 16 * F.wave + fr;
#pragma unroll
        for (int dt = 0; dt < 8; ++dt)
#pragma unroll
            for (int r = 0; r < 4; ++r) { const int d = 16 * dt + 4 * fq + r; Sout[(size_t)d * 128 + c] = S[dt][r]; }
    }
}
DI void gdn_pre_phase(Frame& F) {
    for (int it = F.bid; it < 3072; it += F.G) gdn_pre_item(F, it);
    const f16* Hb = (const f16*)(F.ws + WS_H);
    const int gt = F.bid * NTHR + F.tid, NT = F.G * NTHR;
    for (int idx = gt; idx < 8 * 3 * 3072; idx += NT) { const int ch = idx % 3072, i = (idx / 3072) % 3, b = idx / (3 * 3072); F.out[O_PCONV + idx] = (float)Hb[(size_t)(b * 2048 + 2045 + i) * GDN_LD + ch]; }
    for (int idx = gt; idx < 128 * 3 * 3072; idx += NT) { const int ch = idx % 3072, i = (idx / 3072) % 3, b = idx / (3 * 3072); F.out[O_SCONV + idx] = (float)Hb[(size_t)(MP + b * 8 + 5 + i) * GDN_LD + ch]; }
}
DI void gdn_scan_phase(Frame& F) {
    const float* S0all = F.a->in[I_SGDN]; float* pout = F.out + O_PGDN; float* sout = F.out + O_SGDN;
    if (F.bid < 64 && F.bid < F.G) { const int b = F.bid >> 3, h = F.bid & 7; gdn_scan_seq(F, h, b * 256 + h, 8, 32, b * 2048, 64, nullptr, pout + (size_t)(b * 8 + h) * 128 * 128); }
    const int first = (F.G > 128) ? 64 : 0, nw = F.G - first;
    if (F.bid >= first) for (int s = F.bid - first; s < 1024; s += nw) { const int b = s >> 3, h = s & 7;
        gdn_scan_seq(F, h, 2048 + s, 0, 1, MP + b * 8, 8, S0all + (size_t)s * 128 * 128, sout + (size_t)s * 128 * 128); }
}

constexpr int S5_HS_BYTES = 32 * 136 * 2;
DI float gelu_tanh(float x) { const float z = 0.7978845608028654f * (x + 0.044715f * x * x * x); const float e = __expf(2.f * z); return 0.5f * x * (1.f + (1.f - 2.f / (e + 1.f))); }

DI void s5_seq(Frame& F, int g, int row0, int Lsteps, const float* h0re, const float* h0im, float* ore, float* oim) {
    const Args& A = *F.a;
    const int lane = F.lane, l31 = lane & 31, hh = lane >> 5, fr = lane & 15, fq = lane >> 4;
    LAS f16* HS = (LAS f16*)(F.lds + F.wave * S5_HS_BYTES);
    const f16* Hb = (const f16*)(F.ws + WS_H); f16* Y = (f16*)(F.ws + WS_OG);
    const float dt = __expf(A.in[I_S5_LDT][g]), idt = 1.f / dt;
    float abr[2], abi[2], hre[2], him[2]; h8 bfr[4], cfr[4];
#pragma unroll
    for (int s = 0; s < 2; ++s) { const int p = l31 + 32 * s;
        const float lr = A.in[I_S5_LRE][g * 64 + p], li = A.in[I_S5_LIM][g * 64 + p];
        const float mag = expf(lr * dt); float sn, cs; sincosf(li * dt, &sn, &cs);
        abr[s] = mag * cs; abi[s] = mag * sn;
        const float den = lr * lr + li * li, nr = abr[s] - 1.f;
        const float cr = (nr * lr + abi[s] * li) / den * idt, ci = (abi[s] * lr - nr * li) / den * idt;
        const float* br = A.in[I_S5_BRE] + (size_t)(g * 64 + p) * 16 + 8 * hh; const float* bi = A.in[I_S5_BIM] + (size_t)(g * 64 + p) * 16 + 8 * hh;
#pragma unroll
        for (int e = 0; e < 8; ++e) { bfr[2 * s][e] = (f16)(cr * br[e] - ci * bi[e]); bfr[2 * s + 1][e] = (f16)(cr * bi[e] + ci * br[e]); }
        hre[s] = h0re ? h0re[g * 64 + p] : 0.f; him[s] = h0im ? h0im[g * 64 + p] : 0.f; }
#pragma unroll
    for (int ks = 0; ks < 4; ++ks)
#pragma unroll
        for (int e = 0; e < 8; ++e) { const int k = 32 * ks + 8 * fq + e, p = k >> 1;
            cfr[ks][e] = (k & 1) ? (f16)(-A.in[I_S5_CIM][(size_t)(g * 16 + fr) * 64 + p]) : (f16)(A.in[I_S5_CRE][(size_t)(g * 16 + fr) * 64 + p]); }
    const float dvec = A.in[I_S5_D][g * 16 + fr];
    for (int t0 = 0; t0 < Lsteps; t0 += 32) {
        h8 a;
        if (t0 + l31 < Lsteps) a = *(const GAS h8*)(Hb + (size_t)(row0 + t0 + l31) * S5_LD + g * 16 + 8 * hh);
        else {
#pragma unroll
            for (int e = 0; e < 8; ++e) a[e] = (f16)0.f; }
        f32x16 bu[4];
#pragma unroll
        for (int n = 0; n < 4; ++n) {
#pragma unroll
            for (int r = 0; r < 16; ++r) bu[n][r] = 0.f;
            bu[n] = MFMA32(a, bfr[n], bu[n]); }
        const int ngrp = (Lsteps - t0 >= 32) ? 8 : ((Lsteps - t0) >> 2);
#pragma unroll
        for (int gi = 0; gi < 8; ++gi) {
            if (gi < ngrp) {
                const bool own = (hh == (gi & 1));
#pragma unroll
                for (int s = 0; s < 2; ++s) { float re = hre[s], im = him[s];
#pragma unroll
                    for (int r = 0; r < 4; ++r) { const int reg = 4 * (gi >> 1) + r;
                        const float nre = abr[s] * re - abi[s] * im + bu[2 * s][reg] * dt, nim = abr[s] * im + abi[s] * re + bu[2 * s + 1][reg] * dt;
                        re = nre; im = nim;
                        bu[2 * s][reg] = own ? re : bu[2 * s][reg]; bu[2 * s + 1][reg] = own ? im : bu[2 * s + 1][reg]; }
                    const float xr = __shfl_xor(re, 32), xi = __shfl_xor(im, 32);
                    hre[s] = own ? re : xr; him[s] = own ? im : xi; }
            }
        }
#pragma unroll
        for (int s = 0; s < 2; ++s)
#pragma unroll
            for (int r = 0; r < 16; ++r) { const int t = (r & 3) + 8 * (r >> 2) + 4 * hh; *(LAS unsigned*)(HS + t * 136 + 2 * (l31 + 32 * s)) = pkh(bu[2 * s][r], bu[2 * s + 1][r]); }
        LDS_WAIT(); __builtin_amdgcn_wave_barrier();
        f32x4 y[2];
#pragma unroll
        for (int mt = 0; mt < 2; ++mt) { y[mt] = (f32x4){0.f, 0.f, 0.f, 0.f};
#pragma unroll
            for (int ks = 0; ks < 4; ++ks) { const h8 ha = *(const LAS h8*)(HS + (16 * mt + fr) * 136 + 32 * ks + 8 * fq); y[mt] = MFMA16(ha, cfr[ks], y[mt]); } }
        LDS_WAIT(); __builtin_amdgcn_wave_barrier();
#pragma unroll
        for (int mt = 0; mt < 2; ++mt)
#pragma unroll
            for (int r = 0; r < 4; ++r) { const int t = t0 + 16 * mt + 4 * fq + r;
                if (t < Lsteps) { const size_t row = (size_t)row0 + t; const float u = (float)Hb[row * S5_LD + g * 16 + fr];
                    Y[row * DM + g * 16 + fr] = (f16)gelu_tanh(y[mt][r] + dvec * u); } }
    }
    if (hh == 0) {
#pragma unroll
        for (int s = 0; s < 2; ++s) { ore[g * 64 + l31 + 32 * s] = hre[s]; oim[g * 64 + l31 + 32 * s] = him[s]; } }
}
DI void s5_scan_phase(Frame& F) {
    const Args& A = *F.a;
    if (F.wave < 2) {
        for (int sid = F.bid * 2 + F.wave; sid < 512; sid += F.G * 2) { const int b = sid >> 6, g = sid & 63;
            s5_seq(F, g, b * 2048, 2048, nullptr, nullptr, F.out + O_PS5R + (size_t)b * 4096, F.out + O_PS5I + (size_t)b * 4096); }
    } else {
        for (int sid = F.bid * 6 + (F.wave - 2); sid < 8192; sid += F.G * 6) { const int b = sid >> 6, g = sid & 63;
            s5_seq(F, g, MP + b * 8, 8, A.in[I_SS5R] + (size_t)b * 4096, A.in[I_SS5I] + (size_t)b * 4096, F.out + O_SS5R + (size_t)b * 4096, F.out + O_SS5I + (size_t)b * 4096); }
    }
}

#ifndef MK_PER_PHASE
#define MK_PER_PHASE 0
#endif
constexpr int N_PHASES = 21;
__global__ void __launch_bounds__(NTHR, 2) fwd_kernel(Args args) {
    extern __shared__ __attribute__((aligned(16))) unsigned char lds_raw[];
    Frame F;
    F.lds = (LAS unsigned char*)lds_raw;
    F.tid = threadIdx.x; F.lane = F.tid & 63; F.wave = __builtin_amdgcn_readfirstlane(F.tid >> 6);
    F.G = gridDim.x; F.bid = blockIdx.x; F.a = &args; F.ws = args.ws; F.out = args.out;
    volatile LAS unsigned* MISC = (volatile LAS unsigned*)(F.lds + LDSCTL_OFF);
    for (int u = F.tid; u < (LDS_BYTES - LDSCTL_OFF) / 4; u += NTHR) MISC[u] = 0u;
    __syncthreads();
    XcdBarrier bar; bar.bar = (unsigned*)(F.ws + WS_CTL) + CW_BAR; bar.x = 0; bar.st = nullptr;
    if (!MK_PER_PHASE) bar = xcd_barrier_post((unsigned*)(F.ws + WS_CTL) + CW_BAR, MISC + 8);
    const int lo = args.ph_lo, hi = args.ph_hi;
    LAS unsigned char* lds = F.lds;
    f16* X16 = (f16*)(F.ws + WS_X16); f16* Hbuf = (f16*)(F.ws + WS_H); f16* OGb = (f16*)(F.ws + WS_OG); float* Fb = (float*)(F.ws + WS_F); f16* YG = (f16*)(F.ws + WS_YG);
#define IN(k) (lo <= (k) && (k) < hi)
#define SEAM(k) do { if (!MK_PER_PHASE && IN((k) + 1)) xcd_barrier(bar); } while (0)
#define GEMM_F16(Aop, Wt, N, Out, ldo) do { pg8::Gemm g_{(Aop), (Wt), M, (N), DM}; pg8::StaticOrder S_; S_.init(M, (N), F.G, F.bid); pg8::EpiF16 E_{(Out), (ldo)}; \
        pg8::gemm_phase<pg8::EpiF16, pg8::StaticOrder, true, true>(lds, g_, S_, E_, F.tid); } while (0)
#define GEMM_F32(Aop, Wt, Out) do { pg8::Gemm g_{(Aop), (Wt), M, DM, DM}; pg8::StaticOrder S_; S_.init(M, DM, F.G, F.bid); pg8::EpiF32 E_{(Out), DM}; \
        pg8::gemm_phase<pg8::EpiF32, pg8::StaticOrder, true, true>(lds, g_, S_, E_, F.tid); } while (0)

#define PH_BEGIN() do { int t_ = threadIdx.x; asm volatile("" : "+v"(t_)); F.tid = t_; F.lane = t_ & 63; F.wave = __builtin_amdgcn_readfirstlane(t_ >> 6); } while (0)
#define GLA_LAYER(jl, p0, layer) do { \
        if (IN(p0))     { PH_BEGIN(); GEMM_F16(X16, (const f16*)(F.ws + WS_WGLAIN + (jl) * SZ_WGLAIN), GLA_LD, Hbuf, GLA_LD); SEAM(p0); } \
        if (IN(p0 + 1)) { PH_BEGIN(); gla_pre_phase(F, jl); SEAM(p0 + 1); } \
        if (IN(p0 + 2)) { PH_BEGIN(); gla_scan_phase(F, jl); SEAM(p0 + 2); } \
        if (IN(p0 + 3)) { PH_BEGIN(); GEMM_F32(OGb, (const f16*)(F.ws + WS_WGLAOUT + (jl) * SZ_W1K), Fb); SEAM(p0 + 3); } \
        if (IN(p0 + 4)) { PH_BEGIN(); ln_phase(F, layer, (layer) == 3); SEAM(p0 + 4); } } while (0)

    if (IN(0)) { PH_BEGIN(); p0_prologue(F); SEAM(0); }
    GLA_LAYER(0, 1, 0);
    if (IN(6))  { PH_BEGIN(); GEMM_F16(X16, (const f16*)(F.ws + WS_WGDNIN), GDN_LD, Hbuf, GDN_LD); SEAM(6); }
    if (IN(7))  { PH_BEGIN(); gdn_pre_phase(F); SEAM(7); }
    if (IN(8))  { PH_BEGIN(); gdn_scan_phase(F); SEAM(8); }
    if (IN(9))  { PH_BEGIN(); GEMM_F32(OGb, (const f16*)(F.ws + WS_WGDNOUT), Fb); SEAM(9); }
    if (IN(10)) { PH_BEGIN(); ln_phase(F, 1, false); SEAM(10); }
    if (IN(11)) { PH_BEGIN(); GEMM_F16(X16, (const f16*)(F.ws + WS_WS5IN), S5_LD, Hbuf, S5_LD); SEAM(11); }
    if (IN(12)) { PH_BEGIN(); s5_scan_phase(F); SEAM(12); }
    if (IN(13)) { PH_BEGIN(); pg8::Gemm g_{OGb, (const f16*)(F.ws + WS_WS5GLU), M, 2048, DM}; pg8::StaticOrder S_; S_.init(M, 2048, F.G, F.bid);
                  pg8::EpiGlu E_{YG, Hbuf + 1024, S5_LD, args.in[I_S5_BGLU]};
                  pg8::gemm_phase<pg8::EpiGlu, pg8::StaticOrder, true, true>(lds, g_, S_, E_, F.tid); SEAM(13); }
    if (IN(14)) { PH_BEGIN(); GEMM_F32(YG, (const f16*)(F.ws + WS_WS5OUT), Fb); SEAM(14); }
    if (IN(15)) { PH_BEGIN(); ln_phase(F, 2, false); SEAM(15); }
    GLA_LAYER(1, 16, 3);
#undef IN
#undef SEAM
}

extern "C" void kernel_launch(void* const* d_in, const int* in_sizes, int n_in, void* d_out, int out_size, void* d_ws, size_t ws_size, hipStream_t stream) {
    static int grid = 0;
    if (grid == 0) {
        if (n_in != 32 || (size_t)out_size != O_END || ws_size < WS_END) { fprintf(stderr, "kernel_launch: unexpected shapes (n_in %d, out %d, ws %zu); nothing launched\n", n_in, out_size, ws_size); grid = -1; return; }
        int dev = 0, cus = 0, per_cu = 0;
        if (hipGetDevice(&dev) != hipSuccess || hipDeviceGetAttribute(&cus, hipDeviceAttributeMultiprocessorCount, dev) != hipSuccess) { grid = -1; return; }
        if (hipFuncSetAttribute((const void*)fwd_kernel, hipFuncAttributeMaxDynamicSharedMemorySize, LDS_BYTES) != hipSuccess) { fprintf(stderr, "kernel_launch: hipFuncSetAttribute failed\n"); grid = -1; return; }
        if (hipOccupancyMaxActiveBlocksPerMultiprocessor(&per_cu, (const void*)fwd_kernel, NTHR, LDS_BYTES) != hipSuccess || per_cu < 1) { fprintf(stderr, "kernel_launch: occupancy query says %d blocks per CU\n", per_cu); per_cu = 1; }
        (void)hipGetLastError();
        grid = cus;
    }
    if (grid < 0) return;
    (void)hipMemsetAsync((char*)d_ws + WS_CTL, 0, CTL_ZERO_BYTES, stream);
    Args a{};
    for (int i = 0; i < 32; ++i) a.in[i] = (const float*)d_in[i];
    a.out = (float*)d_out; a.ws = (unsigned char*)d_ws;
#if MK_PER_PHASE
    for (int p = 0; p < N_PHASES; ++p) { a.ph_lo = p; a.ph_hi = p + 1; hipLaunchKernelGGL(fwd_kernel, dim3(grid), dim3(NTHR), LDS_BYTES, stream, a); }
#else
    a.ph_lo = 0; a.ph_hi = N_PHASES;
    hipLaunchKernelGGL(fwd_kernel, dim3(grid), dim3(NTHR), LDS_BYTES, stream, a);
#endif
}
```

Baseline: 2.937 ms.

## Double-buffer chunk staging in GLA/GDN scans with async global-to-LDS loads

The GLA and GDN sequential scans now prefetch the next chunk block into a second LDS buffer with global_load_lds while the current chunk is computed. The V/U operand and the gate rows are fetched into registers one iteration ahead, and the output tile is double-buffered, which removes one barrier per chunk. The chunk layout is reordered so the staged region is contiguous. The pre phases also batch their global loads, with GDN conv inputs and weights staged in LDS first. A DUP_PH macro is added to repeat a phase for timing. The cost is more LDS and registers and a riskier ordering of waits and barriers.

Result: faster. 2.411 ms (-17.9%).

```diff
diff --git a/kernel.hip b/kernel.hip
--- a/kernel.hip
+++ b/kernel.hip
@@ -242,8 +242,10 @@
 static_assert((size_t)M * 1024 * 2 <= 34 * MiB && (size_t)M * GDN_LD * 2 <= 145 * MiB && (size_t)M * 1024 * 4 <= 128 * MiB, "d_ws sizes");
 constexpr int CW_BAR = 1024;
 
-constexpr int GA_ATT = 0, GA_QD = 9216, GA_KET = GA_QD + 17408, GA_VT = GA_KET + 18432, GA_EBL = GA_VT + 36864, GLA_CHK = GA_EBL + 512;
-constexpr int GD_ATT = 0, GD_QD = 9216, GD_NW = GD_QD + 17408, GD_KET = GD_NW + 17408, GD_UT = GD_KET + 18432, GD_GE = GD_UT + 18432, GDN_CHK = GD_GE + 64;
+constexpr int GA_ATT = 0, GA_QD = 9216, GA_KET = GA_QD + 17408, GA_EBL = GA_KET + 18432, GA_VT = GA_EBL + 512, GLA_CHK = GA_VT + 36864;
+constexpr int GA_STAGE = 46080;
+constexpr int GD_ATT = 0, GD_QD = 9216, GD_NW = GD_QD + 17408, GD_KET = GD_NW + 17408, GD_GE = GD_KET + 18432, GD_UT = GD_GE + 64, GDN_CHK = GD_UT + 18432;
+constexpr int GD_STAGE = 63488;
 static_assert(GLA_CHK % 16 == 0 && GDN_CHK % 16 == 0, "chunk blocks are copied in 16-byte pieces");
 static_assert((size_t)1536 * GLA_CHK <= 238 * MiB && (size_t)3072 * GDN_CHK <= 238 * MiB, "chunk area");
 
@@ -428,19 +430,19 @@
     for (int q = 0; q < 4; ++q) { const float p = PSUM[q * 128 + d]; tot += p; pre += (q < tq) ? p : 0.f; }
     {
         const f16* hq = Hb + (size_t)(tq * 16) * GLA_LD + h * 128 + d;
-#pragma unroll 2
-        for (int i = 0; i < 16; ++i) { const int t = tq * 16 + i; const float b = pre + BC[t * 128 + d]; const bool ok = t < nvalid;
-            const float q = ok ? (float)hq[0] : 0.f, k = ok ? (float)hq[512] : 0.f; hq += GLA_LD;
+        f16 qr[16], kr[16];
+#pragma unroll
+        for (int i = 0; i < 16; ++i) { const bool ok = tq * 16 + i < nvalid; qr[i] = ok ? hq[(size_t)i * GLA_LD] : (f16)0.f; kr[i] = ok ? hq[(size_t)i * GLA_LD + 512] : (f16)0.f; }
+        const int c = tid & 255, th = tid >> 8; const f16* hv = Hb + (size_t)(th * 32) * GLA_LD + 1024 + h * 256 + c;
+        h8 vv[4];
+#pragma unroll
+        for (int i = 0; i < 32; ++i) vv[i >> 3][i & 7] = (th * 32 + i < nvalid) ? hv[(size_t)i * GLA_LD] : (f16)0.f;
+#pragma unroll
+        for (int i = 0; i < 16; ++i) { const int t = tq * 16 + i; const float b = pre + BC[t * 128 + d]; const float q = (float)qr[i], k = (float)kr[i];
             QD[t * 136 + d] = (f16)(q * 0.08838834764831845f * __expf(b)); KI[t * 136 + d] = (f16)(k * __expf(-b)); KET[d * 72 + t] = (f16)(k * __expf(tot - b)); }
         if (tq == 0) EBL[d] = __expf(tot);
-    }
-    {
-        const int c = tid & 255, th = tid >> 8; const f16* hv = Hb + (size_t)(th * 32) * GLA_LD + 1024 + h * 256 + c;
-#pragma unroll 1
-        for (int g8 = 0; g8 < 4; ++g8) { h8 vv;
-#pragma unroll
-            for (int e = 0; e < 8; ++e) { const int t = th * 32 + g8 * 8 + e; vv[e] = (t < nvalid) ? hv[0] : (f16)0.f; hv += GLA_LD; }
-            *(LAS h8*)(VT + c * 72 + th * 32 + 8 * g8) = vv; }
+#pragma unroll
+        for (int i = 0; i < 4; ++i) *(LAS h8*)(VT + c * 72 + th * 32 + 8 * i) = vv[i];
     }
     __syncthreads();
     {
@@ -458,28 +460,46 @@
     __syncthreads();
 }
 
-constexpr int GA_OT = GLA_CHK;
+constexpr int GA_OT = 2 * GA_STAGE, GA_OTB = 64 * 264 * 2;
+static_assert(GA_OT + 2 * GA_OTB <= LDSCTL_OFF, "GLA scan LDS");
+DI void gla_stage(const unsigned char* src, LAS unsigned char* dst, int wave, int lane) {
+    for (int p = wave; p < GA_STAGE / 1024; p += NWAVES)
+        __builtin_amdgcn_global_load_lds((const unsigned*)(src + p * 1024 + lane * 16), (LAS unsigned*)(dst + p * 1024), 16, 0, 0);
+}
 DI void gla_scan_seq(Frame& F, int j, int h, int blk0, int bstride, int nchunks, int row0, int nvalid, const float* S0, float* Sout) {
     LAS unsigned char* L = F.lds;
-    const LAS f16* ATT = (const LAS f16*)(L + GA_ATT); const LAS f16* QD = (const LAS f16*)(L + GA_QD); const LAS f16* KET = (const LAS f16*)(L + GA_KET); const LAS f16* VT = (const LAS f16*)(L + GA_VT); const LAS float* EBL = (const LAS float*)(L + GA_EBL);
-    LAS f16* OT = (LAS f16*)(L + GA_OT);
     const f16* Hb = (const f16*)(F.ws + WS_H); f16* OG = (f16*)(F.ws + WS_OG);
     const float* gnp = F.a->in[I_GLA_NG] + j * 256;
-    f32x16 S[4];
+    const unsigned char* blk = F.ws + WS_CHK + (size_t)blk0 * GLA_CHK; const size_t bstep = (size_t)bstride * GLA_CHK;
+    f32x16 S[4]; h8 vb[4];
     {
         const int lane = F.lane, l31 = lane & 31, hh = lane >> 5, c = 32 * F.wave + l31;
+        gla_stage(blk, L, F.wave, lane);
+#pragma unroll
+        for (int ks = 0; ks < 4; ++ks) vb[ks] = *(const GAS h8*)((const f16*)(blk + GA_VT) + c * 72 + 16 * ks + 8 * hh);
 #pragma unroll
         for (int dt = 0; dt < 4; ++dt)
 #pragma unroll
             for (int r = 0; r < 16; ++r) { const int d = 32 * dt + (r & 3) + 8 * (r >> 2) + 4 * hh; S[dt][r] = S0 ? S0[(size_t)d * 256 + c] : 0.f; }
+        VM_WAIT(); __syncthreads();
     }
 #pragma unroll 1
     for (int n = 0; n < nchunks; ++n) {
         int tid = F.tid; asm volatile("" : "+v"(tid));
         const int lane = tid & 63, w = F.wave, l31 = lane & 31, hh = lane >> 5, c = 32 * w + l31;
-        const GAS u32x4* src = (const GAS u32x4*)(F.ws + WS_CHK + (size_t)(blk0 + n * bstride) * GLA_CHK);
-        for (int idx = tid; idx < GLA_CHK / 16; idx += NTHR) ((LAS u32x4*)L)[idx] = src[idx];
-        __syncthreads();
+        const LAS unsigned char* cur = L + (n & 1) * GA_STAGE;
+        const LAS f16* ATT = (const LAS f16*)(cur + GA_ATT); const LAS f16* QD = (const LAS f16*)(cur + GA_QD); const LAS f16* KET = (const LAS f16*)(cur + GA_KET); const LAS float* EBL = (const LAS float*)(cur + GA_EBL);
+        LAS f16* OT = (LAS f16*)(L + GA_OT + (n & 1) * GA_OTB);
+        const bool more = n + 1 < nchunks;
+        const unsigned char* nblk = blk + bstep;
+        h8 vbn[4];
+#pragma unroll
+        for (int ks = 0; ks < 4; ++ks) vbn[ks] = more ? *(const GAS h8*)((const f16*)(nblk + GA_VT) + c * 72 + 16 * ks + 8 * hh) : vb[ks];
+        const int et = tid >> 3, ec0 = (tid & 7) * 32; const size_t erow = (size_t)row0 + n * 64 + et;
+        h8 rr[4];
+#pragma unroll
+        for (int i = 0; i < 4; ++i) rr[i] = (et < nvalid) ? *(const GAS h8*)(Hb + erow * GLA_LD + 2048 + h * 256 + ec0 + 8 * i) : vb[0];
+        if (more) gla_stage(nblk, L + ((n + 1) & 1) * GA_STAGE, w, lane);
         f32x16 o[2];
 #pragma unroll
         for (int it = 0; it < 2; ++it)
@@ -494,9 +514,6 @@
 #pragma unroll
                 for (int it = 0; it < 2; ++it) { const LAS f16* p = QD + (32 * it + l31) * 136 + 32 * dt + 16 * s + 4 * hh;
                     const h8 a = cat44(*(const LAS h4*)p, *(const LAS h4*)(p + 8)); o[it] = MFMA32(a, sb, o[it]); } }
-        h8 vb[4];
-#pragma unroll
-        for (int ks = 0; ks < 4; ++ks) vb[ks] = *(const LAS h8*)(VT + c * 72 + 16 * ks + 8 * hh);
 #pragma unroll
         for (int ks = 0; ks < 4; ++ks)
 #pragma unroll
@@ -511,27 +528,27 @@
             for (int r = 0; r < 16; ++r) S[dt][r] *= EBL[32 * dt + (r & 3) + 8 * (r >> 2) + 4 * hh];
 #pragma unroll
             for (int ks = 0; ks < 4; ++ks) { const h8 a = *(const LAS h8*)(KET + (32 * dt + l31) * 72 + 16 * ks + 8 * hh); S[dt] = MFMA32(a, vb[ks], S[dt]); } }
-        __syncthreads();
+        VM_WAIT(); __syncthreads();
         {
-            const int t = tid >> 3, c0 = (tid & 7) * 32;
             h8 ov[4]; float ss = 0.f;
 #pragma unroll
-            for (int i = 0; i < 4; ++i) { ov[i] = *(const LAS h8*)(OT + t * 264 + c0 + 8 * i);
+            for (int i = 0; i < 4; ++i) { ov[i] = *(const LAS h8*)(OT + et * 264 + ec0 + 8 * i);
 #pragma unroll
                 for (int e = 0; e < 8; ++e) { const float v = (float)ov[i][e]; ss += v * v; } }
             ss += __shfl_xor(ss, 1); ss += __shfl_xor(ss, 2); ss += __shfl_xor(ss, 4);
             const float rstd = 1.f / sqrtf(ss * (1.f / 256.f) + NORM_EPS);
-            if (t < nvalid) { const size_t row = (size_t)row0 + n * 64 + t;
-#pragma unroll
-                for (int i = 0; i < 4; ++i) { const h8 rr = *(const GAS h8*)(Hb + row * GLA_LD + 2048 + h * 256 + c0 + 8 * i);
-                    const f32x4 g0 = *(const f32x4*)(gnp + c0 + 8 * i), g1 = *(const f32x4*)(gnp + c0 + 8 * i + 4);
+            if (et < nvalid) {
+#pragma unroll
+                for (int i = 0; i < 4; ++i) { const f32x4 g0 = *(const f32x4*)(gnp + ec0 + 8 * i), g1 = *(const f32x4*)(gnp + ec0 + 8 * i + 4);
                     float ov_[8];
 #pragma unroll
-                    for (int e = 0; e < 8; ++e) ov_[e] = (float)ov[i][e] * rstd * (e < 4 ? g0[e] : g1[e - 4]) * siluf_((float)rr[e]);
+                    for (int e = 0; e < 8; ++e) ov_[e] = (float)ov[i][e] * rstd * (e < 4 ? g0[e] : g1[e - 4]) * siluf_((float)rr[i][e]);
                     u32x4 wv; wv.x = pkh(ov_[0], ov_[1]); wv.y = pkh(ov_[2], ov_[3]); wv.z = pkh(ov_[4], ov_[5]); wv.w = pkh(ov_[6], ov_[7]);
-                    *(GAS u32x4*)(OG + row * DM + h * 256 + c0 + 8 * i) = wv; } }
+                    *(GAS u32x4*)(OG + erow * DM + h * 256 + ec0 + 8 * i) = wv; } }
         }
-        __syncthreads();
+#pragma unroll
+        for (int ks = 0; ks < 4; ++ks) vb[ks] = vbn[ks];
+        blk = nblk;
     }
     {
         const int lane = F.lane, l31 = lane & 31, hh = lane >> 5, c = 32 * F.wave + l31;
@@ -540,6 +557,7 @@
 #pragma unroll
             for (int r = 0; r < 16; ++r) { const int d = 32 * dt + (r & 3) + 8 * (r >> 2) + 4 * hh; Sout[(size_t)d * 256 + c] = S[dt][r]; }
     }
+    __syncthreads();
 }
 DI void gla_pre_phase(Frame& F, int j) { for (int it = F.bid; it < 1536; it += F.G) gla_pre_item(F, j, it); }
 DI void gla_scan_phase(Frame& F, int j) {
@@ -570,30 +588,30 @@
     int tid = F.tid; asm volatile("" : "+v"(tid));
     const int t = tid >> 3, dseg = tid & 7, d0 = dseg * 16;
     const int lane = tid & 63, fr = lane & 15, fq = lane >> 4;
+    LAS f16* RAW = (LAS f16*)L; LAS float* WC = (LAS float*)(L + 67 * 784);
+    float ga = 0.f, gb = 0.f;
+    if (dseg == 0 && t < nvalid) { ga = (float)Hb[(size_t)t * GDN_LD + 4096 + h]; gb = (float)Hb[(size_t)t * GDN_LD + 4104 + h]; }
+    for (int idx = tid; idx < 67 * 48; idx += NTHR) { const int rr = idx / 48, ch = idx - rr * 48, X = ch >> 4, cc = (ch & 15) * 8, tp = rr - 3, col = X * 1024 + h * 128 + cc;
+        if (tp < nvalid) { u32x4 v = {0u, 0u, 0u, 0u};
+            if (tp >= 0 || first == 0) v = *(const GAS u32x4*)(Hb + (ptrdiff_t)tp * GDN_LD + col);
+            else if (first == 2) { const f32x4 a = *(const f32x4*)(conv0 + (size_t)(3 + tp) * 3072 + col), b = *(const f32x4*)(conv0 + (size_t)(3 + tp) * 3072 + col + 4); v.x = pkh(a.x, a.y); v.y = pkh(a.z, a.w); v.z = pkh(b.x, b.y); v.w = pkh(b.z, b.w); }
+            *(LAS u32x4*)(RAW + rr * 392 + X * 128 + cc) = v; } }
+    for (int idx = tid; idx < 1536; idx += NTHR) { const int X = idx >> 9, i = (idx >> 7) & 3, d = idx & 127; WC[idx] = wconv[(size_t)i * 3072 + X * 1024 + h * 128 + d]; }
+    __syncthreads();
     float qv[16], kv[16], vv[16];
     {
 #pragma unroll
         for (int X = 0; X < 3; ++X) {
-            const int col = X * 1024 + h * 128 + d0;
             float acc[16];
 #pragma unroll
             for (int e = 0; e < 16; ++e) acc[e] = 0.f;
             if (t < nvalid) {
 #pragma unroll
-            for (int i = 0; i < 4; ++i) { const int tp = t - 3 + i;
-                float xr[16];
-                if (tp >= 0 || first == 0) { const h8 a = *(const GAS h8*)(Hb + (ptrdiff_t)tp * GDN_LD + col), b = *(const GAS h8*)(Hb + (ptrdiff_t)tp * GDN_LD + col + 8);
-#pragma unroll
-                    for (int e = 0; e < 8; ++e) { xr[e] = (float)a[e]; xr[8 + e] = (float)b[e]; } }
-                else if (first == 2) {
-#pragma unroll
-                    for (int e = 0; e < 16; ++e) xr[e] = conv0[(size_t)(3 + tp) * 3072 + col + e]; }
-                else {
-#pragma unroll
-                    for (int e = 0; e < 16; ++e) xr[e] = 0.f; }
-#pragma unroll
-                for (int e = 0; e < 16; ++e) acc[e] += wconv[(size_t)i * 3072 + col + e] * xr[e];
-                asm volatile("" ::: "memory"); }
+            for (int i = 0; i < 4; ++i) {
+                const h8 a = *(const LAS h8*)(RAW + (t + i) * 392 + X * 128 + d0), b = *(const LAS h8*)(RAW + (t + i) * 392 + X * 128 + d0 + 8);
+                const LAS float* wp = WC + (X * 4 + i) * 128 + d0;
+#pragma unroll
+                for (int e = 0; e < 8; ++e) { acc[e] += wp[e] * (float)a[e]; acc[8 + e] += wp[8 + e] * (float)b[e]; } }
             }
             const bool ok = t < nvalid;
 #pragma unroll
@@ -613,8 +631,7 @@
         *(LAS u32x4*)(QN + t * 136 + d0) = pq[0]; *(LAS u32x4*)(QN + t * 136 + d0 + 8) = pq[1];
         *(LAS u32x4*)(KN + t * 136 + d0) = pk[0]; *(LAS u32x4*)(KN + t * 136 + d0 + 8) = pk[1];
         if (dseg == 0) { float g = 0.f, be = 0.f;
-            if (t < nvalid) { const float a = (float)Hb[(size_t)t * GDN_LD + 4096 + h], bb = (float)Hb[(size_t)t * GDN_LD + 4104 + h];
-                g = -__expf(F.a->in[I_GDN_ALOG][h]) * softplusf_(a + F.a->in[I_GDN_DTB][h]); be = sigmoidf_(bb); }
+            if (t < nvalid) { g = -__expf(F.a->in[I_GDN_ALOG][h]) * softplusf_(ga + F.a->in[I_GDN_DTB][h]); be = sigmoidf_(gb); }
             Gs[t] = g; BETA[t] = be; }
     }
     __syncthreads();
@@ -707,29 +724,47 @@
     __syncthreads();
 }
 
-constexpr int GD_OT = GDN_CHK;
+constexpr int GD_OT = 2 * GD_STAGE, GD_OTB = 64 * 136 * 2;
+static_assert(GD_OT + 2 * GD_OTB <= LDSCTL_OFF, "GDN scan LDS");
+DI void gdn_stage(const unsigned char* src, LAS unsigned char* dst, int wave, int lane) {
+    for (int p = wave; p < GD_STAGE / 1024; p += NWAVES)
+        __builtin_amdgcn_global_load_lds((const unsigned*)(src + p * 1024 + lane * 16), (LAS unsigned*)(dst + p * 1024), 16, 0, 0);
+}
 DI void gdn_scan_seq(Frame& F, int h, int blk0, int bstride, int nchunks, int row0, int nvalid, const float* S0, float* Sout) {
     LAS unsigned char* L = F.lds;
-    const LAS f16* ATT = (const LAS f16*)(L + GD_ATT); const LAS f16* QD = (const LAS f16*)(L + GD_QD); const LAS f16* NW = (const LAS f16*)(L + GD_NW); const LAS f16* KET = (const LAS f16*)(L + GD_KET); const LAS f16* UT = (const LAS f16*)(L + GD_UT);
-    const LAS float* GEp = (const LAS float*)(L + GD_GE);
-    LAS f16* OT = (LAS f16*)(L + GD_OT);
     const f16* Hb = (const f16*)(F.ws + WS_H); f16* OG = (f16*)(F.ws + WS_OG);
     const float* gnp = F.a->in[I_GDN_NG];
-    f32x4 S[8];
+    const unsigned char* blk = F.ws + WS_CHK + (size_t)blk0 * GDN_CHK; const size_t bstep = (size_t)bstride * GDN_CHK;
+    f32x4 S[8]; h4 uu[4];
     {
         const int lane = F.lane, fr = lane & 15, fq = lane >> 4, c = 16 * F.wave + fr;
+        gdn_stage(blk, L, F.wave, lane);
+#pragma unroll
+        for (int tt = 0; tt < 4; ++tt) uu[tt] = *(const GAS h4*)((const f16*)(blk + GD_UT) + c * 72 + 16 * tt + 4 * fq);
 #pragma unroll
         for (int dt = 0; dt < 8; ++dt)
 #pragma unroll
             for (int r = 0; r < 4; ++r) { const int d = 16 * dt + 4 * fq + r; S[dt][r] = S0 ? S0[(size_t)d * 128 + c] : 0.f; }
+        VM_WAIT(); __syncthreads();
     }
 #pragma unroll 1
     for (int n = 0; n < nchunks; ++n) {
         int tid = F.tid; asm volatile("" : "+v"(tid));
         const int lane = tid & 63, w = F.wave, fr = lane & 15, fq = lane >> 4, c = 16 * w + fr;
-        const GAS u32x4* src = (const GAS u32x4*)(F.ws + WS_CHK + (size_t)(blk0 + n * bstride) * GDN_CHK);
-        for (int idx = tid; idx < GDN_CHK / 16; idx += NTHR) ((LAS u32x4*)L)[idx] = src[idx];
-        __syncthreads();
+        const LAS unsigned char* cur = L + (n & 1) * GD_STAGE;
+        const LAS f16* ATT = (const LAS f16*)(cur + GD_ATT); const LAS f16* QD = (const LAS f16*)(cur + GD_QD); const LAS f16* NW = (const LAS f16*)(cur + GD_NW); const LAS f16* KET = (const LAS f16*)(cur + GD_KET);
+        const LAS float* GEp = (const LAS float*)(cur + GD_GE);
+        LAS f16* OT = (LAS f16*)(L + GD_OT + (n & 1) * GD_OTB);
+        const bool more = n + 1 < nchunks;
+        const unsigned char* nblk = blk + bstep;
+        h4 un[4];
+#pragma unroll
+        for (int tt = 0; tt < 4; ++tt) un[tt] = more ? *(const GAS h4*)((const f16*)(nblk + GD_UT) + c * 72 + 16 * tt + 4 * fq) : uu[tt];
+        const int et = tid >> 3, ec0 = (tid & 7) * 16; const size_t erow = (size_t)row0 + n * 64 + et;
+        h8 zz[2];
+#pragma unroll
+        for (int i = 0; i < 2; ++i) zz[i] = (et < nvalid) ? *(const GAS h8*)(Hb + erow * GDN_LD + 3072 + h * 128 + ec0 + 8 * i) : cat44(uu[0], uu[1]);
+        if (more) gdn_stage(nblk, L + ((n + 1) & 1) * GD_STAGE, w, lane);
         const float ge = GEp[0];
         h8 sb[4];
 #pragma unroll
@@ -738,8 +773,8 @@
             for (int e = 0; e < 4; ++e) { sb[ks][e] = (f16)S[2 * ks][e]; sb[ks][4 + e] = (f16)S[2 * ks + 1][e]; }
         f32x4 vn[4], o[4];
 #pragma unroll
-        for (int tt = 0; tt < 4; ++tt) { const h4 u = *(const LAS h4*)(UT + c * 72 + 16 * tt + 4 * fq);
-            vn[tt] = (f32x4){(float)u[0], (float)u[1], (float)u[2], (float)u[3]}; o[tt] = (f32x4){0.f, 0.f, 0.f, 0.f};
+        for (int tt = 0; tt < 4; ++tt) {
+            vn[tt] = (f32x4){(float)uu[tt][0], (float)uu[tt][1], (float)uu[tt][2], (float)uu[tt][3]}; o[tt] = (f32x4){0.f, 0.f, 0.f, 0.f};
 #pragma unroll
             for (int ks = 0; ks < 4; ++ks) { const LAS f16* p = NW + (16 * tt + fr) * 136 + 32 * ks + 4 * fq; const LAS f16* q = QD + (16 * tt + fr) * 136 + 32 * ks + 4 * fq;
                 vn[tt] = MFMA16(cat44(*(const LAS h4*)p, *(const LAS h4*)(p + 16)), sb[ks], vn[tt]);
@@ -761,27 +796,27 @@
         for (int dt = 0; dt < 8; ++dt) { S[dt] = S[dt] * ge;
 #pragma unroll
             for (int k2 = 0; k2 < 2; ++k2) { const LAS f16* p = KET + (16 * dt + fr) * 72 + 32 * k2 + 4 * fq; S[dt] = MFMA16(cat44(*(const LAS h4*)p, *(const LAS h4*)(p + 16)), vb[k2], S[dt]); } }
-        __syncthreads();
+        VM_WAIT(); __syncthreads();
         {
-            const int t = tid >> 3, c0 = (tid & 7) * 16;
             h8 ov[2]; float ss = 0.f;
 #pragma unroll
-            for (int i = 0; i < 2; ++i) { ov[i] = *(const LAS h8*)(OT + t * 136 + c0 + 8 * i);
+            for (int i = 0; i < 2; ++i) { ov[i] = *(const LAS h8*)(OT + et * 136 + ec0 + 8 * i);
 #pragma unroll
                 for (int e = 0; e < 8; ++e) { const float v = (float)ov[i][e]; ss += v * v; } }
             ss += __shfl_xor(ss, 1); ss += __shfl_xor(ss, 2); ss += __shfl_xor(ss, 4);
             const float rstd = 1.f / sqrtf(ss * (1.f / 128.f) + NORM_EPS);
-            if (t < nvalid) { const size_t row = (size_t)row0 + n * 64 + t;
-#pragma unroll
-                for (int i = 0; i < 2; ++i) { const h8 zz = *(const GAS h8*)(Hb + row * GDN_LD + 3072 + h * 128 + c0 + 8 * i);
-                    const f32x4 g0 = *(const f32x4*)(gnp + c0 + 8 * i), g1 = *(const f32x4*)(gnp + c0 + 8 * i + 4);
+            if (et < nvalid) {
+#pragma unroll
+                for (int i = 0; i < 2; ++i) { const f32x4 g0 = *(const f32x4*)(gnp + ec0 + 8 * i), g1 = *(const f32x4*)(gnp + ec0 + 8 * i + 4);
                     float ov_[8];
 #pragma unroll
-                    for (int e = 0; e < 8; ++e) ov_[e] = (float)ov[i][e] * rstd * (e < 4 ? g0[e] : g1[e - 4]) * siluf_((float)zz[e]);
+                    for (int e = 0; e < 8; ++e) ov_[e] = (float)ov[i][e] * rstd * (e < 4 ? g0[e] : g1[e - 4]) * siluf_((float)zz[i][e]);
                     u32x4 wv; wv.x = pkh(ov_[0], ov_[1]); wv.y = pkh(ov_[2], ov_[3]); wv.z = pkh(ov_[4], ov_[5]); wv.w = pkh(ov_[6], ov_[7]);
-                    *(GAS u32x4*)(OG + row * DM + h * 128 + c0 + 8 * i) = wv; } }
+                    *(GAS u32x4*)(OG + erow * DM + h * 128 + ec0 + 8 * i) = wv; } }
         }
-        __syncthreads();
+#pragma unroll
+        for (int tt = 0; tt < 4; ++tt) uu[tt] = un[tt];
+        blk = nblk;
     }
     {
         const int lane = F.lane, fr = lane & 15, fq = lane >> 4, c = 16 * F.wave + fr;
@@ -790,6 +825,7 @@
 #pragma unroll
             for (int r = 0; r < 4; ++r) { const int d = 16 * dt + 4 * fq + r; Sout[(size_t)d * 128 + c] = S[dt][r]; }
     }
+    __syncthreads();
 }
 DI void gdn_pre_phase(Frame& F) {
     for (int it = F.bid; it < 3072; it += F.G) gdn_pre_item(F, it);
@@ -920,26 +956,31 @@
         pg8::gemm_phase<pg8::EpiF32, pg8::StaticOrder, true, true>(lds, g_, S_, E_, F.tid); } while (0)
 
 #define PH_BEGIN() do { int t_ = threadIdx.x; asm volatile("" : "+v"(t_)); F.tid = t_; F.lane = t_ & 63; F.wave = __builtin_amdgcn_readfirstlane(t_ >> 6); } while (0)
+#ifndef DUP_PH
+#define DUP_PH -1
+#endif
+#define PHASE(k, body) do { if (IN(k)) { PH_BEGIN(); body; if (DUP_PH == (k)) { __syncthreads(); PH_BEGIN(); body; } SEAM(k); } } while (0)
 #define GLA_LAYER(jl, p0, layer) do { \
-        if (IN(p0))     { PH_BEGIN(); GEMM_F16(X16, (const f16*)(F.ws + WS_WGLAIN + (jl) * SZ_WGLAIN), GLA_LD, Hbuf, GLA_LD); SEAM(p0); } \
-        if (IN(p0 + 1)) { PH_BEGIN(); gla_pre_phase(F, jl); SEAM(p0 + 1); } \
-        if (IN(p0 + 2)) { PH_BEGIN(); gla_scan_phase(F, jl); SEAM(p0 + 2); } \
-        if (IN(p0 + 3)) { PH_BEGIN(); GEMM_F32(OGb, (const f16*)(F.ws + WS_WGLAOUT + (jl) * SZ_W1K), Fb); SEAM(p0 + 3); } \
+        PHASE(p0, GEMM_F16(X16, (const f16*)(F.ws + WS_WGLAIN + (jl) * SZ_WGLAIN), GLA_LD, Hbuf, GLA_LD)); \
+        PHASE(p0 + 1, gla_pre_phase(F, jl)); \
+        PHASE(p0 + 2, gla_scan_phase(F, jl)); \
+        PHASE(p0 + 3, GEMM_F32(OGb, (const f16*)(F.ws + WS_WGLAOUT + (jl) * SZ_W1K), Fb)); \
         if (IN(p0 + 4)) { PH_BEGIN(); ln_phase(F, layer, (layer) == 3); SEAM(p0 + 4); } } while (0)
-
-    if (IN(0)) { PH_BEGIN(); p0_prologue(F); SEAM(0); }
+#define GEMM_GLU() do { pg8::Gemm g_{OGb, (const f16*)(F.ws + WS_WS5GLU), M, 2048, DM}; pg8::StaticOrder S_; S_.init(M, 2048, F.G, F.bid); \
+                  pg8::EpiGlu E_{YG, Hbuf + 1024, S5_LD, args.in[I_S5_BGLU]}; \
+                  pg8::gemm_phase<pg8::EpiGlu, pg8::StaticOrder, true, true>(lds, g_, S_, E_, F.tid); } while (0)
+
+    PHASE(0, p0_prologue(F));
     GLA_LAYER(0, 1, 0);
-    if (IN(6))  { PH_BEGIN(); GEMM_F16(X16, (const f16*)(F.ws + WS_WGDNIN), GDN_LD, Hbuf, GDN_LD); SEAM(6); }
-    if (IN(7))  { PH_BEGIN(); gdn_pre_phase(F); SEAM(7); }
-    if (IN(8))  { PH_BEGIN(); gdn_scan_phase(F); SEAM(8); }
-    if (IN(9))  { PH_BEGIN(); GEMM_F32(OGb, (const f16*)(F.ws + WS_WGDNOUT), Fb); SEAM(9); }
+    PHASE(6, GEMM_F16(X16, (const f16*)(F.ws + WS_WGDNIN), GDN_LD, Hbuf, GDN_LD));
+    PHASE(7, gdn_pre_phase(F));
+    PHASE(8, gdn_scan_phase(F));
+    PHASE(9, GEMM_F32(OGb, (const f16*)(F.ws + WS_WGDNOUT), Fb));
     if (IN(10)) { PH_BEGIN(); ln_phase(F, 1, false); SEAM(10); }
-    if (IN(11)) { PH_BEGIN(); GEMM_F16(X16, (const f16*)(F.ws + WS_WS5IN), S5_LD, Hbuf, S5_LD); SEAM(11); }
-    if (IN(12)) { PH_BEGIN(); s5_scan_phase(F); SEAM(12); }
-    if (IN(13)) { PH_BEGIN(); pg8::Gemm g_{OGb, (const f16*)(F.ws + WS_WS5GLU), M, 2048, DM}; pg8::StaticOrder S_; S_.init(M, 2048, F.G, F.bid);
-                  pg8::EpiGlu E_{YG, Hbuf + 1024, S5_LD, args.in[I_S5_BGLU]};
-                  pg8::gemm_phase<pg8::EpiGlu, pg8::StaticOrder, true, true>(lds, g_, S_, E_, F.tid); SEAM(13); }
-    if (IN(14)) { PH_BEGIN(); GEMM_F32(YG, (const f16*)(F.ws + WS_WS5OUT), Fb); SEAM(14); }
+    PHASE(11, GEMM_F16(X16, (const f16*)(F.ws + WS_WS5IN), S5_LD, Hbuf, S5_LD));
+    PHASE(12, s5_scan_phase(F));
+    PHASE(13, GEMM_GLU());
+    PHASE(14, GEMM_F32(YG, (const f16*)(F.ws + WS_WS5OUT), Fb));
     if (IN(15)) { PH_BEGIN(); ln_phase(F, 2, false); SEAM(15); }
     GLA_LAYER(1, 16, 3);
 #undef IN
```
